# Optimization experiments

Measured on AMD Instinct MI355X. Metric: run time of the kernel, lower is better.

The kernel has to match this reference:

```python
"""Hybrid bidirectional encoder trunk (DEPTH layers) applied to two request batches with shared weights.

Each layer: sandwich RMSNorm around (a) a parallel-head-group token mixer and (b) a convolutional gated MLP.
The token mixer uses one combined input projection whose columns are split between
  group A: LongNet-style dilated sliding-window softmax attention, branches (window, dilation) =
           (128,1), (512,4), (2048,16), bidirectional, T5 relative-position bias shared by all layers,
           branch outputs merged by their softmax denominators;
  group B: bidirectional gated DeltaNet (chunked), centred short depthwise conv + SiLU on q/k/v,
           L2-normalised q/k, separate forward/backward decay and beta gates, gated RMSNorm output.
Group outputs are concatenated and sent through one output projection.

Inputs : x_prompt (BATCH, SEQ, D_MODEL), x_sample (DEC_BATCH, DEC_SEQ, D_MODEL), weights.
Outputs: (y_prompt (BATCH, SEQ, D_MODEL), y_sample (DEC_BATCH, DEC_SEQ, D_MODEL)).
"""
import math
import jax
import jax.numpy as jnp
from jax import lax

D_MODEL = 2048
BATCH = 8
SEQ = 4096
DEPTH = 4
DEC_BATCH = 4
DEC_SEQ = 8192

HEAD_DIM = 128
MIX_WIDTH = D_MODEL
ATTN_HEADS = MIX_WIDTH // (2 * HEAD_DIM)
ATTN_WIDTH = ATTN_HEADS * HEAD_DIM
DN_HEADS = (MIX_WIDTH - ATTN_WIDTH) // HEAD_DIM
DN_WIDTH = DN_HEADS * HEAD_DIM
DILATED_BRANCHES = ((128, 1), (512, 4), (2048, 16))
ATTN_BLOCK = 64
NUM_BUCKETS = 32
BUCKET_MAX_DISTANCE = 1024
SHORT_CONV = 3
DN_CHUNK = 64
FFN_CONV = 3
D_FF = 5632
EPS = 1e-6
NEG_INF = -1e30
SPLITS = (ATTN_WIDTH, 2 * ATTN_WIDTH, 3 * ATTN_WIDTH,
          3 * ATTN_WIDTH + 3 * DN_WIDTH,
          3 * ATTN_WIDTH + 4 * DN_WIDTH,
          3 * ATTN_WIDTH + 4 * DN_WIDTH + 2 * DN_HEADS)
IN_COLS = 3 * ATTN_WIDTH + 4 * DN_WIDTH + 4 * DN_HEADS


def rmsnorm(x, gain):
    x32 = x.astype(jnp.float32)
    y = x32 * lax.rsqrt(jnp.mean(x32 * x32, axis=-1, keepdims=True) + EPS)
    return (y * gain.astype(jnp.float32)).astype(x.dtype)


def l2norm(x):
    x32 = x.astype(jnp.float32)
    return x32 * lax.rsqrt(jnp.sum(x32 * x32, axis=-1, keepdims=True) + EPS)


def dwconv_centred(x, w, b=None):
    k = w.shape[0]
    p = k // 2
    s = x.shape[1]
    xp = jnp.pad(x, ((0, 0), (p, p), (0, 0)))
    out = xp[:, 0:s] * w[0]
    for i in range(1, k):
        out = out + xp[:, i:i + s] * w[i]
    if b is not None:
        out = out + b
    return out


def t5_bucket(rel):
    half = NUM_BUCKETS // 2
    max_exact = half // 2
    n = jnp.abs(rel)
    base = jnp.where(rel > 0, half, 0)
    nf = jnp.maximum(n, 1).astype(jnp.float32)
    large = max_exact + (jnp.log(nf / max_exact) / math.log(BUCKET_MAX_DISTANCE / max_exact)
                         * (half - max_exact)).astype(jnp.int32)
    large = jnp.minimum(large, half - 1)
    return base + jnp.where(n < max_exact, n, large)


def dilated_branch(q, k, v, window, dilation, rel_bias):
    b, s, h, dh = q.shape
    radius = window // (2 * dilation)
    blk = ATTN_BLOCK
    l = s // dilation
    nb = -(-l // blk)
    lp = nb * blk
    g = b * dilation

    def to_sub(t):
        x = t.shape[-1]
        return t.reshape(b, l, dilation, h, x).transpose(0, 2, 1, 3, 4).reshape(g, l, h, x)

    def from_sub(t):
        x = t.shape[-1]
        t = t.reshape(g, lp, h, x)[:, :l]
        return t.reshape(b, dilation, l, h, x).transpose(0, 2, 1, 3, 4).reshape(b, s, h, x)

    def key_blocks(t):
        tp = jnp.pad(to_sub(t), ((0, 0), (blk, lp - l + blk), (0, 0), (0, 0))).reshape(g, nb + 2, blk, h, dh)
        return jnp.concatenate([tp[:, :-2], tp[:, 1:-1], tp[:, 2:]], axis=2)

    qb = jnp.pad(to_sub(q), ((0, 0), (0, lp - l), (0, 0), (0, 0))).reshape(g, nb, blk, h, dh)
    kb = key_blocks(k)
    vb = key_blocks(v)
    logits = jnp.einsum('gnqhd,gnkhd->gnqhk', qb.astype(jnp.float32), kb.astype(jnp.float32))
    delta = jnp.arange(3 * blk)[None, :] - blk - jnp.arange(blk)[:, None]
    band = jnp.abs(delta) <= radius
    bias = jnp.take(rel_bias, t5_bucket(delta * dilation), axis=0).transpose(0, 2, 1)
    key_pos = jnp.arange(nb)[:, None] * blk + jnp.arange(3 * blk)[None, :] - blk
    valid = (key_pos >= 0) & (key_pos < l)
    mask = band[None, None, :, None, :] & valid[None, :, None, None, :]
    logits = jnp.where(mask, logits + bias[None, None].astype(jnp.float32), NEG_INF)
    m = jnp.max(logits, axis=-1, keepdims=True)
    p = jnp.exp(logits - m)
    den = jnp.sum(p, axis=-1, keepdims=True)
    o = jnp.einsum('gnqhk,gnkhd->gnqhd', p, vb.astype(jnp.float32))
    return from_sub(o), from_sub(m), from_sub(den)


def dilated_attention(q, k, v, rel_bias):
    outs = [dilated_branch(q, k, v, w, d, rel_bias) for (w, d) in DILATED_BRANCHES]
    m_all = jnp.max(jnp.stack([m for (_, m, _) in outs], axis=0), axis=0)
    num = jnp.zeros(q.shape, jnp.float32)
    den = jnp.zeros(q.shape[:-1] + (1,), jnp.float32)
    for (o, m, s) in outs:
        wgt = jnp.exp(m - m_all)
        num = num + wgt * o
        den = den + wgt * s
    return num / den


def gated_delta_chunked(q, k, v, g, beta):
    b, s, h, dk = q.shape
    dv = v.shape[-1]
    c = DN_CHUNK
    n = s // c

    def to_chunks(t):
        t = t.astype(jnp.float32).reshape((b, n, c) + t.shape[2:])
        return jnp.moveaxis(t, 2, 3)

    qc, kc, vc = to_chunks(q), to_chunks(k), to_chunks(v)
    gc = jnp.cumsum(to_chunks(g), axis=-1)
    bc = to_chunks(beta)
    idx = jnp.arange(c)
    incl = idx[:, None] >= idx[None, :]
    strict = idx[:, None] > idx[None, :]
    decay = jnp.exp(jnp.where(incl, gc[..., :, None] - gc[..., None, :], NEG_INF))
    kk = jnp.einsum('bnhid,bnhjd->bnhij', kc, kc)
    a_mat = jnp.where(strict, kk * decay * bc[..., :, None], 0.0) + jnp.eye(c, dtype=jnp.float32)
    u = lax.linalg.triangular_solve(a_mat, vc * bc[..., None], left_side=True, lower=True, unit_diagonal=True)
    w = lax.linalg.triangular_solve(a_mat, kc * (bc * jnp.exp(gc))[..., None], left_side=True, lower=True,
                                    unit_diagonal=True)
    qk = jnp.einsum('bnhid,bnhjd->bnhij', qc, kc) * decay
    q_dec = qc * jnp.exp(gc)[..., None]
    g_last = gc[..., -1]
    k_dec = kc * jnp.exp(g_last[..., None] - gc)[..., None]

    def step(state, xs):
        u_n, w_n, qk_n, qdec_n, kdec_n, glast_n = xs
        v_new = u_n - jnp.einsum('bhcd,bhde->bhce', w_n, state)
        o_n = jnp.einsum('bhcd,bhde->bhce', qdec_n, state) + jnp.einsum('bhij,bhje->bhie', qk_n, v_new)
        state = state * jnp.exp(glast_n)[..., None, None] + jnp.einsum('bhcd,bhce->bhde', kdec_n, v_new)
        return state, o_n

    xs = tuple(jnp.moveaxis(t, 1, 0) for t in (u, w, qk, q_dec, k_dec, g_last))
    state0 = jnp.zeros((b, h, dk, dv), jnp.float32)
    _, o = lax.scan(step, state0, xs)
    return jnp.swapaxes(jnp.moveaxis(o, 0, 1), 2, 3).reshape(b, s, h, dv)


def token_mixer(h, rel_bias, w_in, dn_conv_w, dn_a_log, dn_dt_bias, attn_out_gain, dn_out_gain, w_out):
    b, s, _ = h.shape
    proj = h @ w_in
    qa, ka, va, qkv_dn, z, beta_logit, a_logit = jnp.split(proj, SPLITS, axis=-1)
    heads = lambda t, nh: t.reshape(b, s, nh, HEAD_DIM)

    attn = dilated_attention(heads(qa, ATTN_HEADS) * (HEAD_DIM ** -0.5), heads(ka, ATTN_HEADS),
                             heads(va, ATTN_HEADS), rel_bias)
    attn = rmsnorm(attn, attn_out_gain)

    qkv_dn = jax.nn.silu(dwconv_centred(qkv_dn, dn_conv_w))
    qd, kd, vd = jnp.split(qkv_dn, 3, axis=-1)
    qd = l2norm(heads(qd, DN_HEADS)) * (HEAD_DIM ** -0.5)
    kd = l2norm(heads(kd, DN_HEADS))
    vd = heads(vd, DN_HEADS).astype(jnp.float32)
    beta = jax.nn.sigmoid(beta_logit.astype(jnp.float32)).reshape(b, s, 2, DN_HEADS)
    g = -jnp.exp(dn_a_log.astype(jnp.float32)) * jax.nn.softplus(
        a_logit.astype(jnp.float32).reshape(b, s, 2, DN_HEADS) + dn_dt_bias.astype(jnp.float32))
    flip = lambda t: jnp.flip(t, axis=1)
    o_fwd = gated_delta_chunked(qd, kd, vd, g[:, :, 0], beta[:, :, 0])
    o_bwd = flip(gated_delta_chunked(flip(qd), flip(kd), flip(vd), flip(g[:, :, 1]), flip(beta[:, :, 1])))
    dn = rmsnorm(o_fwd + o_bwd, dn_out_gain) * jax.nn.silu(heads(z, DN_HEADS).astype(jnp.float32))

    mix = jnp.concatenate([attn.reshape(b, s, ATTN_WIDTH), dn.reshape(b, s, DN_WIDTH)], axis=-1)
    return mix.astype(h.dtype) @ w_out


def conv_ffn(h, w_up, ffn_conv_w, ffn_conv_b, w_down):
    u = dwconv_centred(h @ w_up, ffn_conv_w, ffn_conv_b)
    gate, up = jnp.split(u, 2, axis=-1)
    return (jax.nn.silu(gate) * up) @ w_down


def trunk(x, rel_bias, norm_pre_mix, w_in, dn_conv_w, dn_a_log, dn_dt_bias, attn_out_gain, dn_out_gain,
          w_out, norm_post_mix, norm_pre_ffn, w_up, ffn_conv_w, ffn_conv_b, w_down, norm_post_ffn):
    for l in range(DEPTH):
        mixed = token_mixer(rmsnorm(x, norm_pre_mix[l]), rel_bias, w_in[l], dn_conv_w[l], dn_a_log[l],
                            dn_dt_bias[l], attn_out_gain[l], dn_out_gain[l], w_out[l])
        x = x + rmsnorm(mixed, norm_post_mix[l])
        f = conv_ffn(rmsnorm(x, norm_pre_ffn[l]), w_up[l], ffn_conv_w[l], ffn_conv_b[l], w_down[l])
        x = x + rmsnorm(f, norm_post_ffn[l])
    return x


def setup_inputs(seed: int = 0) -> dict:
    key = jax.random.key(seed)
    ks = jax.random.split(key, 20)
    f32 = jnp.float32
    nrm = lambda k, shape, scale: scale * jax.random.normal(k, shape, f32)
    gain = lambda k, shape: 1.0 + 0.05 * jax.random.normal(k, shape, f32)
    a_init = jax.random.uniform(ks[7], (DEPTH, 2, DN_HEADS), f32, 1.0, 16.0)
    dt = jnp.exp(jax.random.uniform(ks[8], (DEPTH, 2, DN_HEADS), f32, math.log(1e-3), math.log(1e-1)))
    return {
        'x_prompt': jax.random.normal(ks[0], (BATCH, SEQ, D_MODEL), f32),
        'x_sample': jax.random.normal(ks[1], (DEC_BATCH, DEC_SEQ, D_MODEL), f32),
        'rel_bias': nrm(ks[2], (NUM_BUCKETS, ATTN_HEADS), 0.5),
        'norm_pre_mix': gain(ks[3], (DEPTH, D_MODEL)),
        'w_in': nrm(ks[4], (DEPTH, D_MODEL, IN_COLS), D_MODEL ** -0.5),
        'dn_conv_w': nrm(ks[5], (DEPTH, SHORT_CONV, 3 * DN_WIDTH), SHORT_CONV ** -0.5),
        'dn_a_log': jnp.log(a_init),
        'dn_dt_bias': dt + jnp.log(-jnp.expm1(-dt)),
        'attn_out_gain': gain(ks[9], (DEPTH, HEAD_DIM)),
        'dn_out_gain': gain(ks[10], (DEPTH, HEAD_DIM)),
        'w_out': nrm(ks[11], (DEPTH, MIX_WIDTH, D_MODEL), MIX_WIDTH ** -0.5),
        'norm_post_mix': gain(ks[12], (DEPTH, D_MODEL)),
        'norm_pre_ffn': gain(ks[13], (DEPTH, D_MODEL)),
        'w_up': nrm(ks[14], (DEPTH, D_MODEL, 2 * D_FF), D_MODEL ** -0.5),
        'ffn_conv_w': nrm(ks[15], (DEPTH, FFN_CONV, 2 * D_FF), FFN_CONV ** -0.5),
        'ffn_conv_b': nrm(ks[16], (DEPTH, 2 * D_FF), 0.02),
        'w_down': nrm(ks[17], (DEPTH, D_FF, D_MODEL), D_FF ** -0.5),
        'norm_post_ffn': gain(ks[18], (DEPTH, D_MODEL)),
    }


def reference(x_prompt, x_sample, rel_bias, norm_pre_mix, w_in, dn_conv_w, dn_a_log, dn_dt_bias,
              attn_out_gain, dn_out_gain, w_out, norm_post_mix, norm_pre_ffn, w_up, ffn_conv_w, ffn_conv_b,
              w_down, norm_post_ffn):
    y_prompt = trunk(x_prompt, rel_bias, norm_pre_mix, w_in, dn_conv_w, dn_a_log, dn_dt_bias, attn_out_gain,
                     dn_out_gain, w_out, norm_post_mix, norm_pre_ffn, w_up, ffn_conv_w, ffn_conv_b, w_down,
                     norm_post_ffn)
    y_sample = trunk(x_sample, rel_bias, norm_pre_mix, w_in, dn_conv_w, dn_a_log, dn_dt_bias, attn_out_gain,
                     dn_out_gain, w_out, norm_post_mix, norm_pre_ffn, w_up, ffn_conv_w, ffn_conv_b, w_down,
                     norm_post_ffn)
    return (y_prompt, y_sample)
```

## Files before the change

### kernel.hip

```cpp
#include <hip/hip_runtime.h>
#include <cstdio>
#include <cstdint>
namespace pg8 {
#define PG8_LAS __attribute__((address_space(3)))
typedef unsigned short bf16_t;
typedef short bf16x8 __attribute__((ext_vector_type(8)));
typedef float f32x4 __attribute__((ext_vector_type(4)));
typedef unsigned u32x4 __attribute__((ext_vector_type(4)));
constexpr int BM = 256, BK = 64, HALF = 128, HTB = HALF * BK * 2  , STAGE_BYTES = 8 * HTB, NXCD = 8, WGM = 4;

__host__ __device__ __forceinline__ int lds_byte(int r, int c) { const int st = (r >> 4) * 2 + (c >> 5), rr = r & 15, cc = c & 31, ob = rr * 64 + cc * 2; return st * 1024 + (ob ^ (((ob >> 9) & 1) << 5)); }
__host__ __device__ __forceinline__ void stage_rc(int b, int& R, int& C) { const int st = b / 1024, sb = b % 1024, swz = sb ^ (((sb >> 9) & 1) << 5); R = (st >> 1) * 16 + swz / 64; C = (st & 1) * 32 + (swz % 64) / 2; }
__host__ __device__ __forceinline__ int perm32(int rho) { const int n = rho >> 4, i = rho & 15; return 8 * (i >> 2) + 4 * n + (i & 3); }

struct Unit { int pm, pn; };
struct Gemm { const bf16_t* A; const bf16_t* Bt; int M, N, K; };

struct StaticOrder {
    int nM, nN, nwg, G, c, wgm;
    __host__ __device__ void init(int M, int N, int G_, int c_, int wgm_ = WGM) { nM = M / BM; nN = N / BM; nwg = nM * nN; G = G_; c = c_; wgm = wgm_; }
    __host__ __device__ bool next(int i, Unit& u) const {
        const long L = (long)i * G + c; if (L >= nwg) return false;
        int wgid = (int)L; { const int q = nwg / NXCD, r = nwg % NXCD, xcd = wgid % NXCD, off = wgid / NXCD; wgid = (xcd < r ? xcd * (q + 1) : r * (q + 1) + (xcd - r) * q) + off; }
        const int nig = wgm * nN, gid = wgid / nig, fm = gid * wgm, gsz = (nM - fm) < wgm ? (nM - fm) : wgm;
        u.pm = fm + ((wgid % nig) % gsz); u.pn = (wgid % nig) / gsz; return true;
    }
    __device__ __forceinline__ void a_ready(const Unit&) const {}
    __device__ __forceinline__ void done(const Unit&) const {}
};
__device__ __forceinline__ unsigned cvt_pk_bf16(float lo, float hi) { unsigned r; asm volatile("v_cvt_pk_bf16_f32 %0, %1, %2" : "=v"(r) : "v"(lo), "v"(hi)); return r; }
struct EpiRoute {
    static constexpr bool PERM = true, AFTER_DRAIN = false;
    bf16_t* d0; bf16_t* d1; bf16_t* d2; float* gates;
    int ld0, ld1, ld2, t1, t2, t3;
    __device__ __forceinline__ void operator()(const f32x4 (&acc)[2][2][4][2], const Unit& u, int wr, int wc, int fr, int fq) const {
        const int row0 = u.pm * BM + wr * 64 + fr;
        if (u.pn >= t3) {
            if (wc == 0) {
#pragma unroll
                for (int ai = 0; ai < 2; ++ai)
#pragma unroll
                    for (int m = 0; m < 4; ++m) { float* rowp = gates + (size_t)(row0 + ai * HALF + m * 16) * 32 + 8 * fq;
                        *(f32x4*)(rowp) = acc[ai][0][m][0]; *(f32x4*)(rowp + 4) = acc[ai][0][m][1]; }
            }
            return;
        }
        bf16_t* base; int ldc, colt;
        if (u.pn < t1) { base = d0; ldc = ld0; colt = u.pn * BM; }
        else if (u.pn < t2) { base = d1; ldc = ld1; colt = (u.pn - t1) * BM; }
        else { base = d2; ldc = ld2; colt = (u.pn - t2) * BM; }
        const int col0 = colt + wc * 32 + 8 * fq;
#pragma unroll
        for (int ai = 0; ai < 2; ++ai)
#pragma unroll
            for (int m = 0; m < 4; ++m) { bf16_t* rowp = base + (size_t)(row0 + ai * HALF + m * 16) * ldc + col0;
#pragma unroll
                for (int bj = 0; bj < 2; ++bj) { const f32x4 v0 = acc[ai][bj][m][0], v1 = acc[ai][bj][m][1];
                    u32x4 w; w.x = cvt_pk_bf16(v0[0], v0[1]); w.y = cvt_pk_bf16(v0[2], v0[3]); w.z = cvt_pk_bf16(v1[0], v1[1]); w.w = cvt_pk_bf16(v1[2], v1[3]);
                    *(u32x4*)(rowp + bj * HALF) = w; } }
    }
};

constexpr int E_DFF = 5632, E_NUP = 11264;
__device__ __forceinline__ float dpp_ror1(float x) { return __builtin_bit_cast(float, __builtin_amdgcn_mov_dpp(__builtin_bit_cast(int, x), 0x121, 0xf, 0xf, true)); }
__device__ __forceinline__ float dpp_rol1(float x) { return __builtin_bit_cast(float, __builtin_amdgcn_mov_dpp(__builtin_bit_cast(int, x), 0x12F, 0xf, 0xf, true)); }
typedef unsigned u32x2 __attribute__((ext_vector_type(2)));
struct EpiGate {
    static constexpr bool PERM = true, AFTER_DRAIN = false;
    bf16_t* GA; bf16_t* EDGE; const float* cw; const float* cb;
    __device__ __forceinline__ void operator()(const f32x4 (&acc)[2][2][4][2], const Unit& u, int wr, int wc, int fr, int fq) const {
        const int rowb = u.pm * BM + wr * 64;
        f32x4 WT[2][8];
#pragma unroll
        for (int n = 0; n < 2; ++n) {
            const int ch0 = u.pn * 128 + wc * 32 + fq * 8 + n * 4;
            WT[n][0] = *(const f32x4*)(cw + ch0); WT[n][1] = *(const f32x4*)(cw + E_NUP + ch0); WT[n][2] = *(const f32x4*)(cw + 2 * E_NUP + ch0);
            WT[n][3] = *(const f32x4*)(cw + E_DFF + ch0); WT[n][4] = *(const f32x4*)(cw + E_NUP + E_DFF + ch0); WT[n][5] = *(const f32x4*)(cw + 2 * E_NUP + E_DFF + ch0);
            WT[n][6] = *(const f32x4*)(cb + ch0); WT[n][7] = *(const f32x4*)(cb + E_DFF + ch0);
        }
#pragma unroll
        for (int n = 0; n < 2; ++n) {
            const int ch0 = u.pn * 128 + wc * 32 + fq * 8 + n * 4;
            const f32x4 wg0 = WT[n][0], wg1 = WT[n][1], wg2 = WT[n][2], wu0 = WT[n][3], wu1 = WT[n][4], wu2 = WT[n][5], bg = WT[n][6], bu = WT[n][7];
#pragma unroll
            for (int ai = 0; ai < 2; ++ai) {
                const int blk = (rowb + ai * HALF) >> 6;
#pragma unroll
                for (int m = 0; m < 4; ++m) {
                    const f32x4 cg = acc[ai][0][m][n], cu = acc[ai][1][m][n];
                    float o[4];
#pragma unroll
                    for (int i = 0; i < 4; ++i) {
                        const float sgp = (m > 0 && fr == 15) ? acc[ai][0][m > 0 ? m - 1 : 0][n][i] : cg[i], sup = (m > 0 && fr == 15) ? acc[ai][1][m > 0 ? m - 1 : 0][n][i] : cu[i];
                        const float sgn = (m < 3 && fr == 0) ? acc[ai][0][m < 3 ? m + 1 : 3][n][i] : cg[i], sun = (m < 3 && fr == 0) ? acc[ai][1][m < 3 ? m + 1 : 3][n][i] : cu[i];
                        const float pg = dpp_ror1(sgp), pu = dpp_ror1(sup), ng = dpp_rol1(sgn), nu = dpp_rol1(sun);
                        const float g = wg0[i] * pg + wg1[i] * cg[i] + wg2[i] * ng + bg[i];
                        const float uu = wu0[i] * pu + wu1[i] * cu[i] + wu2[i] * nu + bu[i];
                        o[i] = g * __builtin_amdgcn_rcpf(1.f + __expf(-g)) * uu;
                    }
                    const bool edge = (m == 0 && fr == 0) || (m == 3 && fr == 15);
                    if (!edge) { u32x2 w; w.x = cvt_pk_bf16(o[0], o[1]); w.y = cvt_pk_bf16(o[2], o[3]); *(u32x2*)(GA + (size_t)(rowb + ai * HALF + m * 16 + fr) * E_DFF + ch0) = w; }
                    if (m == 0 && fr < 2) { bf16_t* ep = EDGE + ((size_t)blk * 4 + fr) * E_NUP + ch0;
                        u32x2 w; w.x = cvt_pk_bf16(cg[0], cg[1]); w.y = cvt_pk_bf16(cg[2], cg[3]); *(u32x2*)ep = w; w.x = cvt_pk_bf16(cu[0], cu[1]); w.y = cvt_pk_bf16(cu[2], cu[3]); *(u32x2*)(ep + E_DFF) = w; }
                    if (m == 3 && fr >= 14) { bf16_t* ep = EDGE + ((size_t)blk * 4 + 2 + (fr - 14)) * E_NUP + ch0;
                        u32x2 w; w.x = cvt_pk_bf16(cg[0], cg[1]); w.y = cvt_pk_bf16(cg[2], cg[3]); *(u32x2*)ep = w; w.x = cvt_pk_bf16(cu[0], cu[1]); w.y = cvt_pk_bf16(cu[2], cu[3]); *(u32x2*)(ep + E_DFF) = w; }
                }
            }
        }
    }
};
template <class Epi, class Sched, bool ALIGN_EPI = false, bool SP2 = false>
__device__ __forceinline__ void gemm_phase(PG8_LAS unsigned char* lds, const Gemm g, const Sched& S, const Epi& E) {
    int tid_ = threadIdx.x; asm volatile("" : "+v"(tid_));
    const int tid = tid_, wid = __builtin_amdgcn_readfirstlane(tid >> 6), lane = tid & 63, wr = wid >> 2, wc = wid & 3, fr = lane & 15, fq = lane >> 4;
    const int K = g.K, nt = K / BK;
    unsigned voffA[2], voffB[2];
#pragma unroll
    for (int i = 0; i < 2; ++i) { int R, C; stage_rc(tid * 16 + i * 8192, R, C); const int Rb = Epi::PERM ? ((R & ~31) + perm32(R & 31)) : R;
        voffA[i] = (unsigned)(R * K + C) * 2u; voffB[i] = (unsigned)(Rb * K + C) * 2u; }
    const size_t kstep = (size_t)(BK * 2);
    const size_t hstep = (size_t)HALF * K * 2;
    const size_t tstep = 2 * hstep;
    const unsigned ldsw = (unsigned)wid * 1024u;
    const int aoff = lds_byte(wr * 64 + fr, fq * 8), boff = lds_byte(wc * 32 + fr, fq * 8);
#define PG8_SA(b, h) (((b) * 2 + (h)) * HTB)
#define PG8_SB(b, h) ((4 + (b) * 2 + (h)) * HTB)
#define PG8_STAGE(bufoff, gbase, voff) do { _Pragma("unroll") for (int _i = 0; _i < 2; ++_i) \
        __builtin_amdgcn_global_load_lds((const unsigned*)((const char*)(gbase) + (voff)[_i]), (PG8_LAS unsigned*)(lds + (bufoff) + ldsw + _i * 8192), 16, 0, 0); } while (0)
#define PG8_LDA(dst, b, h) do { _Pragma("unroll") for (int m = 0; m < 4; ++m) _Pragma("unroll") for (int k = 0; k < 2; ++k) dst[m][k] = *(const PG8_LAS bf16x8*)(lds + PG8_SA(b, h) + aoff + m * 2048 + k * 1024); } while (0)
#define PG8_LDB(dst, b, h) do { _Pragma("unroll") for (int n = 0; n < 2; ++n) _Pragma("unroll") for (int k = 0; k < 2; ++k) dst[n][k] = *(const PG8_LAS bf16x8*)(lds + PG8_SB(b, h) + boff + n * 2048 + k * 1024); } while (0)
#define PG8_MMA(ai, bj, At, Bt) do { __builtin_amdgcn_s_setprio(1); _Pragma("unroll") for (int m = 0; m < 4; ++m) _Pragma("unroll") for (int n = 0; n < 2; ++n) _Pragma("unroll") for (int k = 0; k < 2; ++k) \
        acc[ai][bj][m][n] = __builtin_amdgcn_mfma_f32_16x16x32_bf16(Bt[n][k], At[m][k], acc[ai][bj][m][n], 0, 0, 0); __builtin_amdgcn_s_setprio(0); } while (0)
#define PG8_WAIT_V(n) asm volatile("s_waitcnt vmcnt(" #n ")" ::: "memory")
#define PG8_WAIT_L(n) asm volatile("s_waitcnt lgkmcnt(" #n ")" ::: "memory")
#define PG8_BAR __builtin_amdgcn_s_barrier()
#define PG8_SCHED __builtin_amdgcn_sched_barrier(0)
    Unit cur, nxt; int ui = 0;
    if (!S.next(0, cur)) return;
    f32x4 acc[2][2][4][2];
#pragma unroll
    for (int a = 0; a < 2; ++a)
#pragma unroll
        for (int b = 0; b < 2; ++b)
#pragma unroll
            for (int m = 0; m < 4; ++m)
#pragma unroll
                for (int n = 0; n < 2; ++n) acc[a][b][m][n] = (f32x4){0.f, 0.f, 0.f, 0.f};
    bf16x8 At[4][2], B0[2][2], B1[2][2];
    const char* cA = (const char*)g.A + (size_t)cur.pm * tstep; const char* cB = (const char*)g.Bt + (size_t)cur.pn * tstep;
    S.a_ready(cur);
    if constexpr (SP2) {
        PG8_STAGE(PG8_SB(0, 0), cB, voffB); PG8_STAGE(PG8_SB(0, 1), cB + hstep, voffB); PG8_STAGE(PG8_SA(0, 0), cA, voffA); PG8_STAGE(PG8_SA(0, 1), cA + hstep, voffA);
        if (wr == 1) PG8_BAR;
        PG8_WAIT_V(2); PG8_BAR;
        PG8_STAGE(PG8_SB(1, 0), cB + kstep, voffB); PG8_STAGE(PG8_SA(1, 0), cA + kstep, voffA); PG8_STAGE(PG8_SB(1, 1), cB + hstep + kstep, voffB);
        PG8_WAIT_V(6); PG8_BAR;
    } else {
        PG8_STAGE(PG8_SB(0, 0), cB, voffB); PG8_STAGE(PG8_SA(0, 0), cA, voffA); PG8_STAGE(PG8_SB(0, 1), cB + hstep, voffB); PG8_STAGE(PG8_SA(0, 1), cA + hstep, voffA);
        if (wr == 1) PG8_BAR;
        PG8_WAIT_V(4); PG8_BAR;
        PG8_STAGE(PG8_SB(1, 0), cB + kstep, voffB); PG8_STAGE(PG8_SA(1, 0), cA + kstep, voffA); PG8_STAGE(PG8_SB(1, 1), cB + hstep + kstep, voffB);
        PG8_WAIT_V(6); PG8_BAR;
    }
    for (;;) {
        const bool has_next = S.next(ui + 1, nxt);
        const char* nA = has_next ? (const char*)g.A + (size_t)nxt.pm * tstep : cA; const char* nB = has_next ? (const char*)g.Bt + (size_t)nxt.pn * tstep : cB;
        for (int t = 0; t < nt; t += 2) {
            const bool last = (t == nt - 2);
            const char* a1 = cA + (size_t)(t + 1) * kstep;
            const char* a2 = last ? nA : cA + (size_t)(t + 2) * kstep; const char* b2 = last ? nB : cB + (size_t)(t + 2) * kstep;
            const char* a3 = a2 + kstep; const char* b3 = b2 + kstep;
            if (last && has_next) S.a_ready(nxt);
            if constexpr (SP2) {
            PG8_LDB(B0, 0, 0); PG8_LDB(B1, 0, 1); PG8_SCHED; PG8_LDA(At, 0, 0); PG8_STAGE(PG8_SA(1, 1), a1 + hstep, voffA);
            PG8_WAIT_V(8); PG8_WAIT_L(0); PG8_BAR; PG8_MMA(0, 0, At, B0); PG8_MMA(0, 1, At, B1); PG8_BAR; PG8_SCHED;
            PG8_LDA(At, 0, 1); PG8_STAGE(PG8_SB(0, 0), b2, voffB); PG8_STAGE(PG8_SB(0, 1), b2 + hstep, voffB); PG8_STAGE(PG8_SA(0, 0), a2, voffA);
            PG8_WAIT_V(8); PG8_WAIT_L(0); PG8_BAR; PG8_MMA(1, 0, At, B0); PG8_MMA(1, 1, At, B1); PG8_BAR; PG8_SCHED;
            PG8_LDB(B0, 1, 0); PG8_LDB(B1, 1, 1); PG8_SCHED; PG8_LDA(At, 1, 0); PG8_STAGE(PG8_SA(0, 1), a2 + hstep, voffA);
            PG8_WAIT_V(8); PG8_WAIT_L(0); PG8_BAR; PG8_MMA(0, 0, At, B0); PG8_MMA(0, 1, At, B1); PG8_BAR; PG8_SCHED;
            PG8_LDA(At, 1, 1); PG8_STAGE(PG8_SB(1, 0), b3, voffB); PG8_STAGE(PG8_SB(1, 1), b3 + hstep, voffB); PG8_STAGE(PG8_SA(1, 0), a3, voffA);
            PG8_WAIT_V(8); PG8_WAIT_L(0); PG8_BAR; PG8_MMA(1, 0, At, B0); PG8_MMA(1, 1, At, B1); PG8_BAR; PG8_SCHED;
            } else {
            PG8_LDB(B0, 0, 0); PG8_SCHED; PG8_LDA(At, 0, 0); PG8_STAGE(PG8_SA(1, 1), a1 + hstep, voffA);
            PG8_WAIT_L(8); PG8_BAR; PG8_WAIT_L(0); PG8_MMA(0, 0, At, B0); PG8_BAR; PG8_SCHED;
            PG8_LDB(B1, 0, 1); PG8_STAGE(PG8_SB(0, 0), b2, voffB);
            PG8_BAR; PG8_WAIT_L(0); PG8_MMA(0, 1, At, B1); PG8_BAR;
            PG8_LDA(At, 0, 1); PG8_STAGE(PG8_SA(0, 0), a2, voffA);
            PG8_BAR; PG8_WAIT_L(0); PG8_MMA(1, 0, At, B0); PG8_BAR; PG8_SCHED;
            PG8_STAGE(PG8_SB(0, 1), b2 + hstep, voffB);
            PG8_WAIT_V(6); PG8_BAR; PG8_MMA(1, 1, At, B1); PG8_BAR;
            PG8_LDB(B0, 1, 0); PG8_SCHED; PG8_LDA(At, 1, 0); PG8_STAGE(PG8_SA(0, 1), a2 + hstep, voffA);
            PG8_WAIT_L(8); PG8_BAR; PG8_WAIT_L(0); PG8_MMA(0, 0, At, B0); PG8_BAR; PG8_SCHED;
            PG8_LDB(B1, 1, 1); PG8_STAGE(PG8_SB(1, 0), b3, voffB);
            PG8_BAR; PG8_WAIT_L(0); PG8_MMA(0, 1, At, B1); PG8_BAR;
            PG8_LDA(At, 1, 1); PG8_STAGE(PG8_SA(1, 0), a3, voffA);
            PG8_BAR; PG8_WAIT_L(0); PG8_MMA(1, 0, At, B0); PG8_BAR; PG8_SCHED;
            PG8_STAGE(PG8_SB(1, 1), b3 + hstep, voffB);
            PG8_WAIT_V(6); PG8_BAR; PG8_MMA(1, 1, At, B1); PG8_BAR;
            }
        }
        if constexpr (ALIGN_EPI) { if (wr == 0) PG8_BAR; }
        if constexpr (!Epi::AFTER_DRAIN) { E(acc, cur, wr, wc, fr, fq); S.done(cur); }
        if (!has_next) break;
#pragma unroll
        for (int a = 0; a < 2; ++a)
#pragma unroll
            for (int b = 0; b < 2; ++b)
#pragma unroll
                for (int m = 0; m < 4; ++m)
#pragma unroll
                    for (int n = 0; n < 2; ++n) acc[a][b][m][n] = (f32x4){0.f, 0.f, 0.f, 0.f};
        cur = nxt; cA = nA; cB = nB; ++ui;
        if constexpr (ALIGN_EPI) { if (wr == 1) PG8_BAR; }
    }
    PG8_WAIT_V(0);
    if constexpr (!ALIGN_EPI) { if (wr == 0) PG8_BAR; }
    PG8_BAR;
    if constexpr (Epi::AFTER_DRAIN) { E.fused(acc, cur, wr, wc, fr, fq, lds, wid, lane); S.done(cur); }
#undef PG8_SA
#undef PG8_SB
#undef PG8_STAGE
#undef PG8_LDA
#undef PG8_LDB
#undef PG8_MMA
#undef PG8_WAIT_V
#undef PG8_WAIT_L
#undef PG8_BAR
#undef PG8_SCHED
}
}
#define LAS __attribute__((address_space(3)))
#define XB_TMO      128
#define XB_XCNT(j)  (256  + 64 * (j))
#define XB_XSUB(j)  (1280 + 64 * (j))
#define XB_XGEN(j)  (2304 + 64 * (j))
#define XB_TOP      3328
#define XB_TOPGEN   3392
#define XCD_BAR_WORDS 3456
#define XB_SPIN_CAP (1u << 18)

__device__ __forceinline__ unsigned xb_ld(unsigned* p)              { return __hip_atomic_load(p, __ATOMIC_RELAXED, __HIP_MEMORY_SCOPE_AGENT); }
__device__ __forceinline__ unsigned xb_add(unsigned* p, unsigned v) { return __hip_atomic_fetch_add(p, v, __ATOMIC_RELAXED, __HIP_MEMORY_SCOPE_AGENT); }
__device__ __forceinline__ unsigned xb_xcc_id() { return (unsigned)__builtin_amdgcn_s_getreg((3 << 11) | 20) & 0xFu; }
#define XB_SPIN(cond, bar) do { unsigned _sp = 0; while (cond) { __builtin_amdgcn_s_sleep(1); \
    if ((++_sp & 255u) == 0u) { if (xb_ld(&(bar)[XB_TMO])) break; if (_sp > XB_SPIN_CAP) { atomicAdd(&(bar)[XB_TMO], 1u); break; } } } } while (0)

struct XcdBarrier {
    unsigned* bar; unsigned x;
    volatile LAS unsigned* st;
};

__device__ __forceinline__ XcdBarrier xcd_barrier_post(unsigned* bar, volatile LAS unsigned* st) {
    XcdBarrier b; b.bar = bar; b.x = xb_xcc_id(); b.st = st;
    if (threadIdx.x == 0) (void)xb_add(&bar[XB_XCNT(b.x)], 1u);
    return b;
}
__device__ __forceinline__ void xcd_barrier_complete(unsigned* bar, unsigned x, unsigned& nloc, unsigned& nx) {
    const unsigned G = gridDim.x * gridDim.y * gridDim.z;
    unsigned sum, cnt, mine, sp = 0u;
    for (;;) {
        sum = 0u; cnt = 0u; mine = 0u;
#pragma unroll
        for (unsigned j = 0; j < 16; ++j) { const unsigned c = xb_ld(&bar[XB_XCNT(j)]); sum += c; cnt += (c > 0u) ? 1u : 0u; mine = (j == x) ? c : mine; }
        if (sum == G) break;
        __builtin_amdgcn_s_sleep(1);
        if ((++sp & 255u) == 0u) { if (xb_ld(&bar[XB_TMO])) break; if (sp > XB_SPIN_CAP) { atomicAdd(&bar[XB_TMO], 1u); break; } }
    }
    nloc = mine > 0u ? mine : 1u; nx = cnt > 0u ? cnt : 1u;
}

__device__ __forceinline__ void xcd_barrier(const XcdBarrier& b) {
    asm volatile("s_waitcnt vmcnt(0)" ::: "memory");
    __syncthreads();
    if (threadIdx.x == 0) {
        unsigned* bar = b.bar;
        __builtin_amdgcn_s_waitcnt(0);
        unsigned nloc = b.st[0], nx = b.st[1];
        if (nloc == 0u) { xcd_barrier_complete(bar, b.x, nloc, nx); b.st[0] = nloc; b.st[1] = nx; }
        const unsigned old = xb_add(&bar[XB_XSUB(b.x)], 1u);
        const unsigned gen = old / nloc;
        if (old + 1u == (gen + 1u) * nloc) {
            __builtin_amdgcn_fence(__ATOMIC_RELEASE, "agent");
            asm volatile("s_waitcnt vmcnt(0)" ::: "memory");
            const unsigned og = xb_add(&bar[XB_TOP], 1u);
            const unsigned tg = og / nx;
            if (og + 1u == (tg + 1u) * nx) xb_add(&bar[XB_TOPGEN], 1u);
            else XB_SPIN(xb_ld(&bar[XB_TOPGEN]) == tg, bar);
            __builtin_amdgcn_fence(__ATOMIC_ACQUIRE, "agent");
            xb_add(&bar[XB_XGEN(b.x)], 1u);
            asm volatile("s_waitcnt vmcnt(0)" ::: "memory");
        } else {
            XB_SPIN(xb_ld(&bar[XB_XGEN(b.x)]) == gen, bar);
            __builtin_amdgcn_fence(__ATOMIC_ACQUIRE, "agent");
            asm volatile("s_waitcnt vmcnt(0)" ::: "memory");
        }
    }
    __syncthreads();
}
constexpr int DM = 2048, DEPTH = 4, NH = 8, HD = 128, DFF = 5632, NUP = 2 * DFF;
constexpr int INC = 7200, INP = 7424;
constexpr int TG = 65536, NGRP = 1, THALF = 32768;
#define EPS (oc(1e-6f))
constexpr int NWAVES = 8, NTHR = 512;
constexpr size_t MiB = 1u << 20;
constexpr size_t WS_CTL = 0, CTL_ZERO_BYTES = 64 * 1024;
constexpr size_t WS_BIAS = 512 * 1024;
constexpr size_t WS_WIN = 1 * MiB, WS_WOUT = 30 * MiB, WS_WUP = 38 * MiB, WS_WDN = 82 * MiB;
constexpr size_t WS_H = 104 * MiB;
constexpr size_t WS_QKVA = 360 * MiB;
constexpr size_t WS_QKVD = 744 * MiB;
constexpr size_t WS_Z = 1128 * MiB;
constexpr size_t WS_GATES = 1256 * MiB;
constexpr size_t WS_BG = 1264 * MiB;
constexpr size_t WS_QKVN = 1272 * MiB;
constexpr size_t WS_OF = 1656 * MiB, WS_OB = 1784 * MiB;
constexpr size_t WS_MIX = WS_QKVN;
constexpr size_t WS_MIXED = WS_QKVA;
constexpr size_t WS_ATTP = WS_QKVD;
constexpr size_t WS_ATTML = 1912 * MiB;
constexpr size_t WS_GACT = 360 * MiB;
constexpr size_t WS_EDGE = 1128 * MiB;
constexpr size_t WS_F = 1272 * MiB;
__host__ __device__ __forceinline__ constexpr size_t ws_h(int) { return WS_H; }
constexpr size_t WS_SC = 1924 * MiB;
constexpr size_t WS_END = 1936 * MiB;
constexpr int CW_BAR = 1024;
constexpr int CW_ATTQ = 8192;
constexpr int RING_BYTES = 131072, LDS_BYTES = 163840, MISC_OFF = LDS_BYTES - 512;

#define GAS __attribute__((address_space(1)))
typedef unsigned short bf16;
typedef unsigned v4u __attribute__((ext_vector_type(4)));
typedef unsigned v2u __attribute__((ext_vector_type(2)));
typedef float f32x4 __attribute__((ext_vector_type(4)));
#define DI __device__ __forceinline__
DI int otid() { int t = threadIdx.x; asm volatile("" : "+v"(t)); return t; }
DI int obid() { int b = blockIdx.x; asm volatile("" : "+s"(b)); return b; }
DI float oc(float c) { asm volatile("" : "+v"(c)); return c; }
DI float shx(float v, int m) { return __builtin_bit_cast(float, __builtin_amdgcn_ds_bpermute(((otid() & 63) ^ m) << 2, __builtin_bit_cast(int, v))); }
DI void dma16(const void* g, LAS void* l) {
    asm volatile("s_mov_b32 m0, %1\n\ts_nop 0\n\tglobal_load_lds_dwordx4 %0, off" :: "v"(g), "s"((unsigned)(size_t)l) : "memory", "m0"); }
DI void dma16s(const void* sbase, unsigned voff, LAS void* l) {
    asm volatile("s_mov_b32 m0, %2\n\ts_nop 0\n\tglobal_load_lds_dwordx4 %0, %1" :: "v"(voff), "s"(sbase), "s"((unsigned)(size_t)l) : "memory", "m0"); }
template <int N> DI float row_ror(float x) { return __builtin_bit_cast(float, __builtin_amdgcn_mov_dpp(__builtin_bit_cast(int, x), 0x120 + N, 0xf, 0xf, true)); }
DI float xr_max(float x) {
    auto s = __builtin_amdgcn_permlane16_swap(__builtin_bit_cast(unsigned, x), __builtin_bit_cast(unsigned, x), false, false);
    x = fmaxf(__builtin_bit_cast(float, s[0]), __builtin_bit_cast(float, s[1]));
    auto t = __builtin_amdgcn_permlane32_swap(__builtin_bit_cast(unsigned, x), __builtin_bit_cast(unsigned, x), false, false);
    return fmaxf(__builtin_bit_cast(float, t[0]), __builtin_bit_cast(float, t[1])); }
DI float xr_sum(float x) {
    auto s = __builtin_amdgcn_permlane16_swap(__builtin_bit_cast(unsigned, x), __builtin_bit_cast(unsigned, x), false, false);
    x = __builtin_bit_cast(float, s[0]) + __builtin_bit_cast(float, s[1]);
    auto t = __builtin_amdgcn_permlane32_swap(__builtin_bit_cast(unsigned, x), __builtin_bit_cast(unsigned, x), false, false);
    return __builtin_bit_cast(float, t[0]) + __builtin_bit_cast(float, t[1]); }
DI float bf2f(unsigned v) { return __uint_as_float(v << 16); }
DI float bflo(unsigned w) { return __uint_as_float(w << 16); }
DI float bfhi(unsigned w) { return __uint_as_float(w & 0xffff0000u); }
typedef __bf16 bf16x2v __attribute__((ext_vector_type(2)));
typedef float f32x2v __attribute__((ext_vector_type(2)));
DI unsigned cvtpk(float lo, float hi) { return __builtin_bit_cast(unsigned, __builtin_convertvector((f32x2v){lo, hi}, bf16x2v)); }
DI unsigned pk2(float lo, float hi) { return cvtpk(lo, hi); }
DI unsigned f2bf(float f) { return cvtpk(f, 0.f) & 0xffffu; }
DI float wave_sum(float v) {
#pragma unroll
    for (int o = 1; o < 64; o <<= 1) v += shx(v, o);
    return v;
}
DI float siluf(float x) { return x / (1.f + __expf(-x)); }
DI size_t grow(int, int r) { return (size_t)r; }
DI void seq_of(int r, int& s0, int& L) { if (r < 32768) { s0 = r & ~4095; L = 4096; } else { s0 = 32768 + ((r - 32768) & ~8191); L = 8192; } }

struct Args { const float* in[18]; float* out; unsigned char* ws; int s_lo, s_hi; };
typedef const __attribute__((address_space(4))) Args CArgs;

DI void ph_bias(const float* rel_bias, float* tab) {
    const int i = obid() * NTHR + otid();
    if (i < 3 * 129 * 8) {
        const int br = i / (129 * 8), h = (i / 129) & 7, j = i % 129 - 64, d = br == 0 ? 1 : (br == 1 ? 4 : 16);
        const int rel = j * d, n = rel < 0 ? -rel : rel, base = rel > 0 ? 16 : 0;
        const float nf = (float)(n > 1 ? n : 1);
        int large = 8 + (int)(__builtin_amdgcn_logf(nf * 0.125f) * oc(8.f / 7.f)); large = large < 15 ? large : 15;
        const int bucket = base + (n < 8 ? n : large);
        tab[i] = rel_bias[bucket * 8 + h];
    }
}
DI void transpose_item(const float* W, int K, int N, bf16* WT, LAS float* scr, int item, int lane, int nscale, float scale, bool gatemap = false) {
    const int nblk = N / 32, kb = item / nblk, nb = item % nblk, k0 = 64 * kb, n0 = 32 * nb;
    int d0 = n0; if (gatemap) { const int ch = n0 >= DFF ? n0 - DFF : n0; d0 = 256 * (ch >> 7) + (n0 >= DFF ? 128 : 0) + (ch & 127); }
    const float sc = (n0 < nscale) ? scale : 1.f;
#pragma unroll 8
    for (int i = 0; i < 32; ++i) { const int kk = 2 * i + (lane >> 5); scr[kk * 33 + (lane & 31)] = W[(size_t)(k0 + kk) * N + n0 + (lane & 31)] * sc; }
    asm volatile("s_waitcnt lgkmcnt(0)" ::: "memory");
    const int c = lane & 7;
#pragma unroll
    for (int j = 0; j < 4; ++j) { const int n = (lane >> 3) + 8 * j; const LAS float* s = scr + (8 * c) * 33 + n;
        v4u o; o.x = pk2(s[0 * 33], s[1 * 33]); o.y = pk2(s[2 * 33], s[3 * 33]); o.z = pk2(s[4 * 33], s[5 * 33]); o.w = pk2(s[6 * 33], s[7 * 33]);
        *(v4u*)(WT + (size_t)(d0 + n) * K + k0 + 8 * c) = o; }
    asm volatile("s_waitcnt lgkmcnt(0)" ::: "memory");
}
DI void ph_weights(CArgs& a, int l, LAS unsigned char* lds) {
    const int tid = otid(), lane = tid & 63, wave = __builtin_amdgcn_readfirstlane(tid >> 6);
    LAS float* scr = (LAS float*)(lds + wave * 16384);
    const int gw = obid() * NWAVES + wave, NGW = gridDim.x * NWAVES;
    const float* Win = a.in[4] + (size_t)l * DM * INC; const float* Wout = a.in[10] + (size_t)l * DM * DM;
    const float* Wup = a.in[13] + (size_t)l * DM * NUP; const float* Wdn = a.in[16] + (size_t)l * DFF * DM;
    bf16* Tin = (bf16*)(a.ws + WS_WIN); bf16* Tout = (bf16*)(a.ws + WS_WOUT); bf16* Tup = (bf16*)(a.ws + WS_WUP); bf16* Tdn = (bf16*)(a.ws + WS_WDN);
    constexpr int I_IN = (DM / 64) * (INC / 32), I_OUT = (DM / 64) * (DM / 32), I_UP = (DM / 64) * (NUP / 32), I_DN = (DFF / 64) * (DM / 32);
    for (int it = gw; it < I_IN + I_OUT + I_UP + I_DN; it += NGW) {
        int r = it;
        if (r < I_IN) { transpose_item(Win, DM, INC, Tin, scr, r, lane, 1024, oc(0.08838834764831845f)); continue; } r -= I_IN;
        if (r < I_OUT) { transpose_item(Wout, DM, DM, Tout, scr, r, lane, 0, 1.f); continue; } r -= I_OUT;
        if (r < I_UP) { transpose_item(Wup, DM, NUP, Tup, scr, r, lane, 0, 1.f, true); continue; } r -= I_UP;
        transpose_item(Wdn, DFF, DM, Tdn, scr, r, lane, 0, 1.f);
    }
    v4u* z = (v4u*)(Tin + (size_t)INC * DM); const int nz = (INP - INC) * DM / 8;
    const unsigned z0 = (unsigned)otid() >> 31;
    for (int i = obid() * NTHR + tid; i < nz; i += gridDim.x * NTHR) z[i] = (v4u){z0, z0, z0, z0};
}
DI void load_xrow(CArgs& a, int l, size_t R, int lane, f32x4 (&v)[8]) {
    if (l == 0) { const f32x4* x = (const f32x4*)((int)R < 32768 ? a.in[0] + R * DM : a.in[1] + (R - 32768) * DM);
#pragma unroll
        for (int j = 0; j < 8; ++j) v[j] = x[lane + 64 * j]; }
    else { const v2u* x = (const v2u*)(a.out + R * DM);
#pragma unroll
        for (int j = 0; j < 8; ++j) { const v2u w = x[lane + 64 * j]; v[j] = (f32x4){bflo(w.x), bfhi(w.x), bflo(w.y), bfhi(w.y)}; } }
}
DI float sumsq8(const f32x4 (&v)[8]) { float s = 0.f;
#pragma unroll
    for (int j = 0; j < 8; ++j) s += (v[j].x * v[j].x + v[j].y * v[j].y) + (v[j].z * v[j].z + v[j].w * v[j].w);
    return s; }
DI void cvt_row(const v2u (&w)[8], f32x4 (&v)[8]) {
#pragma unroll
    for (int j = 0; j < 8; ++j) v[j] = (f32x4){bflo(w[j].x), bfhi(w[j].x), bflo(w[j].y), bfhi(w[j].y)}; }
DI void ld_row_bf16(const bf16* rowp, int lane, v2u (&w)[8]) { const v2u* p = (const v2u*)rowp;
#pragma unroll
    for (int j = 0; j < 8; ++j) w[j] = __builtin_nontemporal_load(p + lane + 64 * j); }
DI void st_row_bf16(bf16* rowp, int lane, const f32x4 (&v)[8], float sc, const f32x4* gain) { v2u* o = (v2u*)rowp;
#pragma unroll
    for (int j = 0; j < 8; ++j) { const f32x4 gg = gain[lane + 64 * j]; v2u w; w.x = cvtpk(v[j].x * sc * gg.x, v[j].y * sc * gg.y); w.y = cvtpk(v[j].z * sc * gg.z, v[j].w * sc * gg.w); o[lane + 64 * j] = w; } }
DI void ph_prenorm(CArgs& a, int l, int g) {
    const int lane = otid() & 63, wave = __builtin_amdgcn_readfirstlane(otid() >> 6), gw = obid() * NWAVES + wave, NGW = gridDim.x * NWAVES;
    const f32x4* gain = (const f32x4*)(a.in[3] + (size_t)l * DM); bf16* H = (bf16*)(a.ws + ws_h(g));
    for (int r = gw; r < TG; r += 2 * NGW) {
        const int r1 = r + NGW;
        f32x4 va[8], vb[8]; load_xrow(a, l, grow(g, r), lane, va); load_xrow(a, l, grow(g, r1), lane, vb);
        st_row_bf16(H + (size_t)r * DM, lane, va, rsqrtf(wave_sum(sumsq8(va)) * (1.f / DM) + EPS), gain);
        st_row_bf16(H + (size_t)r1 * DM, lane, vb, rsqrtf(wave_sum(sumsq8(vb)) * (1.f / DM) + EPS), gain);
    }
}
template <int PV> DI void postmix_row(CArgs& a, int g, int r, size_t R, int lane, const v2u (&mw)[8], f32x4 (&x)[8], const f32x4* g1, const f32x4* g2) {
    f32x4 v[8]; cvt_row(mw, v);
    const float rinv = rsqrtf(wave_sum(sumsq8(v)) * (1.f / DM) + EPS);
    v2u* xo = PV ? (v2u*)((bf16*)(a.ws + WS_QKVN) + R * DM) : (v2u*)(a.out + R * DM);
#pragma unroll
    for (int j = 0; j < 8; ++j) { const f32x4 gg = g1[lane + 64 * j]; x[j] = x[j] + v[j] * rinv * gg; v2u w; w.x = cvtpk(x[j].x, x[j].y); w.y = cvtpk(x[j].z, x[j].w); xo[lane + 64 * j] = w; }
    st_row_bf16((bf16*)(a.ws + (PV ? WS_QKVD : ws_h(g))) + (size_t)r * DM, lane, x, rsqrtf(wave_sum(sumsq8(x)) * (1.f / DM) + EPS), g2);
}
template <int PV> DI void ph_postmix(CArgs& a, int l, int g) {
    const int lane = otid() & 63, wave = __builtin_amdgcn_readfirstlane(otid() >> 6), gw = obid() * NWAVES + wave, NGW = gridDim.x * NWAVES;
    const f32x4* g1 = (const f32x4*)(a.in[11] + (size_t)l * DM); const f32x4* g2 = (const f32x4*)(a.in[12] + (size_t)l * DM);
    const bf16* MX = (const bf16*)(a.ws + WS_MIXED);
    for (int rr = gw; rr < TG; rr += 2 * NGW) {
        const int r = TG - 1 - rr, r1 = r - NGW; const size_t R = grow(g, r), R1 = grow(g, r1);
        v2u ma[8], mb[8]; f32x4 xa[8], xb[8];
        ld_row_bf16(MX + (size_t)r * DM, lane, ma); load_xrow(a, l, R, lane, xa); ld_row_bf16(MX + (size_t)r1 * DM, lane, mb); load_xrow(a, l, R1, lane, xb);
        postmix_row<PV>(a, g, r, R, lane, ma, xa, g1, g2); postmix_row<PV>(a, g, r1, R1, lane, mb, xb, g1, g2);
    }
}
template <int PV> DI void postffn_row(CArgs& a, int l, int g, int r, size_t R, int lane, const v2u (&fw)[8], const v2u (&xw)[8], const f32x4* g1) {
    f32x4 v[8], x[8]; cvt_row(fw, v); cvt_row(xw, x);
    const float rinv = rsqrtf(wave_sum(sumsq8(v)) * (1.f / DM) + EPS);
#pragma unroll
    for (int j = 0; j < 8; ++j) { const f32x4 gg = g1[lane + 64 * j]; v[j] = x[j] + v[j] * rinv * gg; }
    if (l == DEPTH - 1) { f32x4* xo = PV ? (f32x4*)((float*)(a.ws + WS_QKVA) + R * DM) : (f32x4*)(a.out + R * DM);
#pragma unroll
        for (int j = 0; j < 8; ++j) xo[lane + 64 * j] = v[j]; }
    else { v2u* xo = PV ? (v2u*)((bf16*)(a.ws + WS_QKVA) + R * DM) : (v2u*)(a.out + R * DM);
#pragma unroll
        for (int j = 0; j < 8; ++j) { v2u w; w.x = cvtpk(v[j].x, v[j].y); w.y = cvtpk(v[j].z, v[j].w); xo[lane + 64 * j] = w; }
        st_row_bf16((bf16*)(a.ws + (PV ? WS_QKVD : ws_h(g))) + (size_t)r * DM, lane, v, rsqrtf(wave_sum(sumsq8(v)) * (1.f / DM) + EPS), (const f32x4*)(a.in[3] + (size_t)(l + 1) * DM)); }
}
template <int PV> DI void ph_postffn(CArgs& a, int l, int g) {
    const int lane = otid() & 63, wave = __builtin_amdgcn_readfirstlane(otid() >> 6), gw = obid() * NWAVES + wave, NGW = gridDim.x * NWAVES;
    const f32x4* g1 = (const f32x4*)(a.in[17] + (size_t)l * DM); const bf16* FB = (const bf16*)(a.ws + WS_F);
    for (int rr = gw; rr < TG; rr += 4 * NGW) {
        const int r = TG - 1 - rr, r1 = r - NGW, r2 = r - 2 * NGW, r3 = r - 3 * NGW; const size_t R = grow(g, r), R1 = grow(g, r1), R2 = grow(g, r2), R3 = grow(g, r3);
        v2u fa[8], fb[8], fc[8], fd[8], xa[8], xb[8], xc[8], xd[8];
        ld_row_bf16(FB + (size_t)r * DM, lane, fa); ld_row_bf16((const bf16*)(a.out + R * DM), lane, xa); ld_row_bf16(FB + (size_t)r1 * DM, lane, fb); ld_row_bf16((const bf16*)(a.out + R1 * DM), lane, xb);
        ld_row_bf16(FB + (size_t)r2 * DM, lane, fc); ld_row_bf16((const bf16*)(a.out + R2 * DM), lane, xc); ld_row_bf16(FB + (size_t)r3 * DM, lane, fd); ld_row_bf16((const bf16*)(a.out + R3 * DM), lane, xd);
        postffn_row<PV>(a, l, g, r, R, lane, fa, xa, g1); postffn_row<PV>(a, l, g, r1, R1, lane, fb, xb, g1); postffn_row<PV>(a, l, g, r2, R2, lane, fc, xc, g1); postffn_row<PV>(a, l, g, r3, R3, lane, fd, xd, g1);
    }
}
DI void ph_attn_simple(CArgs& a, int l) {
    const int lane = otid() & 63, wave = __builtin_amdgcn_readfirstlane(otid() >> 6), gw = obid() * NWAVES + wave, NGW = gridDim.x * NWAVES;
    const int ks = lane >> 4, dg = lane & 15;
    const bf16* QA = (const bf16*)(a.ws + WS_QKVA); bf16* MIX = (bf16*)(a.ws + WS_MIX);
    const float* tab = (const float*)(a.ws + WS_BIAS); const float* gain = a.in[8] + (size_t)l * HD;
    float gn[8];
#pragma unroll
    for (int i = 0; i < 8; ++i) gn[i] = gain[dg * 8 + i];
    for (int task = gw; task < TG * NH; task += NGW) {
        const int r = task >> 3, h = task & 7; int s0, L; seq_of(r, s0, L); const int p = r - s0;
        float q[8]; { const v4u w = *(const v4u*)(QA + (size_t)r * 3072 + h * HD + dg * 8);
            q[0] = bflo(w.x); q[1] = bfhi(w.x); q[2] = bflo(w.y); q[3] = bfhi(w.y); q[4] = bflo(w.z); q[5] = bfhi(w.z); q[6] = bflo(w.w); q[7] = bfhi(w.w); }
        float m = -1e30f, den = 0.f, o[8];
#pragma unroll
        for (int i = 0; i < 8; ++i) o[i] = 0.f;
        for (int br = 0; br < 3; ++br) {
            const int d = br == 0 ? 1 : (br == 1 ? 4 : 16);
            for (int it = 0; it < 33; ++it) {
                const int j = -64 + 4 * it + ks, pos = p + j * d;
                const bool valid = (j <= 64) && pos >= 0 && pos < L;
                float part = 0.f; const bf16* krow = QA + (size_t)(s0 + (valid ? pos : p)) * 3072 + h * HD + dg * 8;
                if (valid) { const v4u w = *(const v4u*)(krow + 1024);
                    part = q[0] * bflo(w.x) + q[1] * bfhi(w.x) + q[2] * bflo(w.y) + q[3] * bfhi(w.y) + q[4] * bflo(w.z) + q[5] * bfhi(w.z) + q[6] * bflo(w.w) + q[7] * bfhi(w.w); }
                part += shx(part, 1); part += shx(part, 2); part += shx(part, 4); part += shx(part, 8);
                if (valid) {
                    const float s = part + tab[(br * 8 + h) * 129 + (j + 64)];
                    const float mn = fmaxf(m, s), sc = __expf(m - mn), pw = __expf(s - mn);
                    const v4u w = *(const v4u*)(krow + 2048);
                    den = den * sc + pw; m = mn;
                    o[0] = o[0] * sc + pw * bflo(w.x); o[1] = o[1] * sc + pw * bfhi(w.x); o[2] = o[2] * sc + pw * bflo(w.y); o[3] = o[3] * sc + pw * bfhi(w.y);
                    o[4] = o[4] * sc + pw * bflo(w.z); o[5] = o[5] * sc + pw * bfhi(w.z); o[6] = o[6] * sc + pw * bflo(w.w); o[7] = o[7] * sc + pw * bfhi(w.w);
                }
            }
        }
        float ma = fmaxf(m, shx(m, 16)); ma = fmaxf(ma, shx(ma, 32));
        const float wg = __expf(m - ma);
        den *= wg; den += shx(den, 16); den += shx(den, 32);
        const float inv = 1.f / den; float ss = 0.f;
#pragma unroll
        for (int i = 0; i < 8; ++i) { float v = o[i] * wg; v += shx(v, 16); v += shx(v, 32); o[i] = v * inv; ss += o[i] * o[i]; }
        ss += shx(ss, 1); ss += shx(ss, 2); ss += shx(ss, 4); ss += shx(ss, 8);
        const float rinv = rsqrtf(ss * (1.f / HD) + EPS);
        if (ks == 0) { v4u w; w.x = pk2(o[0] * rinv * gn[0], o[1] * rinv * gn[1]); w.y = pk2(o[2] * rinv * gn[2], o[3] * rinv * gn[3]);
            w.z = pk2(o[4] * rinv * gn[4], o[5] * rinv * gn[5]); w.w = pk2(o[6] * rinv * gn[6], o[7] * rinv * gn[7]);
            *(v4u*)(MIX + (size_t)r * DM + h * HD + dg * 8) = w; }
    }
}

typedef short bf16x8 __attribute__((ext_vector_type(8)));
typedef short s16x4 __attribute__((ext_vector_type(4)));
typedef float f32x16 __attribute__((ext_vector_type(16)));
#define MFMA16(a, b, c) __builtin_amdgcn_mfma_f32_16x16x32_bf16((a), (b), (c), 0, 0, 0)
#define MFMA32(a, b, c) __builtin_amdgcn_mfma_f32_32x32x16_bf16((a), (b), (c), 0, 0, 0)
constexpr int VP = 272;
constexpr int ATT_WAVE_LDS = 32 * VP + 576;
DI void ph_attn_mfma(CArgs& a, LAS unsigned char* lds) {
    const int lane = otid() & 63, wave = __builtin_amdgcn_readfirstlane(otid() >> 6), gw = obid() * NWAVES + wave, NGW = gridDim.x * NWAVES;
    const int h5 = lane >> 5, ql = lane & 31;
    const bf16* QA = (const bf16*)(a.ws + WS_QKVA);
    const float* tab = (const float*)(a.ws + WS_BIAS);
    LAS unsigned char* vl = lds + wave * ATT_WAVE_LDS; LAS float* bl = (LAS float*)(vl + 32 * VP);
    const int i16 = lane & 15, q4 = i16 >> 2, p4 = i16 & 3, blk = (lane >> 4) & 1;
    for (int task = gw; task < 3 * 8192; task += NGW) {
        const int br = task >> 13, rem = task & 8191, h = rem >> 10, bidx = rem & 1023;
        const int d = br == 0 ? 1 : (br == 1 ? 4 : 16);
        int s0, L, within; if (bidx < 512) { s0 = (bidx >> 7) * 4096; L = 4096; within = bidx & 127; } else { s0 = 16384 + ((bidx - 512) >> 8) * 8192; L = 8192; within = (bidx - 512) & 255; }
        const int nsub = L / d, nqb = nsub >> 5, res = within / nqb, qb = within % nqb;
        for (int i = lane; i < 129; i += 64) bl[i] = tab[(br * 8 + h) * 129 + i];
        const bf16* base = QA + (size_t)(s0 + res) * 3072 + h * HD + 8 * h5;
        bf16x8 qf[8];
        { const bf16* qp = base + (size_t)(32 * qb + ql) * d * 3072;
#pragma unroll
          for (int ks = 0; ks < 8; ++ks) qf[ks] = *(const bf16x8*)(qp + 16 * ks); }
        f32x16 S[5];
#pragma unroll
        for (int kb = 0; kb < 5; ++kb) {
#pragma unroll
            for (int i = 0; i < 16; ++i) S[kb][i] = 0.f;
            const int mk0 = 32 * (qb + kb - 2);
            if (mk0 >= 0 && mk0 < nsub) {
                const bf16* kp = base + 1024 + (size_t)(mk0 + ql) * d * 3072;
                bf16x8 kf[8];
#pragma unroll
                for (int ks = 0; ks < 8; ++ks) kf[ks] = *(const bf16x8*)(kp + 16 * ks);
#pragma unroll
                for (int ks = 0; ks < 8; ++ks) S[kb] = MFMA32(kf[ks], qf[ks], S[kb]);
            }
        }
        float m = -1e30f;
#pragma unroll
        for (int kb = 0; kb < 5; ++kb) { const int mk0 = 32 * (qb + kb - 2); const bool bv = (mk0 >= 0 && mk0 < nsub);
#pragma unroll
            for (int i = 0; i < 16; ++i) { const int idx = 32 * kb + (i & 3) + 8 * (i >> 2) + 4 * h5 - ql; const bool ok = bv && idx >= 0 && idx <= 128;
                const float v = ok ? S[kb][i] + bl[ok ? idx : 0] : -1e30f; S[kb][i] = v; m = fmaxf(m, v); } }
        m = fmaxf(m, shx(m, 32));
        float den = 0.f;
#pragma unroll
        for (int kb = 0; kb < 5; ++kb)
#pragma unroll
            for (int i = 0; i < 16; ++i) { const float v = S[kb][i]; const float p = v > -1e29f ? __expf(v - m) : 0.f; S[kb][i] = p; den += p; }
        den += shx(den, 32);
        f32x16 O[4];
#pragma unroll
        for (int db = 0; db < 4; ++db)
#pragma unroll
            for (int i = 0; i < 16; ++i) O[db][i] = 0.f;
#pragma unroll
        for (int kb = 0; kb < 5; ++kb) {
            const int mk0 = 32 * (qb + kb - 2);
            if (mk0 >= 0 && mk0 < nsub) {
                v4u vr[8];
#pragma unroll
                for (int it = 0; it < 8; ++it) { const int row = 4 * it + (lane >> 4);
                    vr[it] = *(const v4u*)(QA + (size_t)(s0 + res + (size_t)(mk0 + row) * d) * 3072 + 2048 + h * HD + 8 * (lane & 15)); }
#pragma unroll
                for (int it = 0; it < 8; ++it) { const int row = 4 * it + (lane >> 4); *(LAS v4u*)(vl + row * VP + 16 * (lane & 15)) = vr[it]; }
#pragma unroll
                for (int s = 0; s < 2; ++s) {
                    v4u pw; pw.x = cvtpk(S[kb][8 * s + 0], S[kb][8 * s + 1]); pw.y = cvtpk(S[kb][8 * s + 2], S[kb][8 * s + 3]); pw.z = cvtpk(S[kb][8 * s + 4], S[kb][8 * s + 5]); pw.w = cvtpk(S[kb][8 * s + 6], S[kb][8 * s + 7]);
                    const bf16x8 pf = __builtin_bit_cast(bf16x8, pw);
#pragma unroll
                    for (int db = 0; db < 4; ++db) {
                        const s16x4 lo = __builtin_amdgcn_ds_read_tr16_b64_v4i16((LAS s16x4*)(vl + (16 * s + 4 * h5 + q4) * VP + (32 * db + 16 * blk + 4 * p4) * 2));
                        const s16x4 hi = __builtin_amdgcn_ds_read_tr16_b64_v4i16((LAS s16x4*)(vl + (16 * s + 8 + 4 * h5 + q4) * VP + (32 * db + 16 * blk + 4 * p4) * 2));
                        const bf16x8 vf = __builtin_shufflevector(lo, hi, 0, 1, 2, 3, 4, 5, 6, 7);
                        O[db] = MFMA32(vf, pf, O[db]);
                    }
                }
            }
        }
        const float inv = 1.f / den; const size_t row = (size_t)(s0 + res) + (size_t)(32 * qb + ql) * d;
        bf16* op = (bf16*)(a.ws + WS_ATTP) + ((size_t)br * TG + row) * 1024 + h * HD + 4 * h5;
#pragma unroll
        for (int db = 0; db < 4; ++db)
#pragma unroll
            for (int i4 = 0; i4 < 4; ++i4) { v2u w; w.x = cvtpk(O[db][4 * i4] * inv, O[db][4 * i4 + 1] * inv); w.y = cvtpk(O[db][4 * i4 + 2] * inv, O[db][4 * i4 + 3] * inv);
                *(v2u*)(op + 32 * db + 8 * i4) = w; }
        if (h5 == 0) { float* ml = (float*)(a.ws + WS_ATTML) + (((size_t)br * TG + row) * 8 + h) * 2; *(f32x2v*)ml = (f32x2v){m, den}; }
    }
}
DI bf16x8 pack8(const f32x4 lo, const f32x4 hi) { v4u p; p.x = cvtpk(lo[0], lo[1]); p.y = cvtpk(lo[2], lo[3]); p.z = cvtpk(hi[0], hi[1]); p.w = cvtpk(hi[2], hi[3]); return __builtin_bit_cast(bf16x8, p); }

struct AttnTile { int br, h, d, s0, nsub, res, mq0; };
DI AttnTile attn_decode(int tile) {
    AttnTile T; T.h = tile / 1536; int r = tile - T.h * 1536, L, within;
    if (r < 768) { const int sq = r / 96, rr = r - sq * 96; T.s0 = sq * 4096; L = 4096; T.br = rr >> 5; within = rr & 31; }
    else { r -= 768; const int sq = r / 192, rr = r - sq * 192; T.s0 = 32768 + sq * 8192; L = 8192; T.br = rr >> 6; within = rr & 63; }
    T.d = 1 << (2 * T.br);
    const int lgd = 2 * T.br, lgn = (L == 4096 ? 5 : 6) - lgd; T.nsub = L >> lgd; T.res = within >> lgn; T.mq0 = (within & ((1 << lgn) - 1)) << 7; return T;
}
constexpr int NATT = 3 * NH * (TG / 128);
template <int AV> DI void ph_attn2(CArgs& a, LAS unsigned char* lds, int l, int g, int qset = 0) {
    const int t = otid(), lane = t & 63, wave = __builtin_amdgcn_readfirstlane(t >> 6), ql = lane & 15, g4 = lane >> 4, q4 = ql >> 2, p4 = ql & 3;
    LAS unsigned char* Ki = lds; LAS unsigned char* Vi = lds + 65536;
    LAS float* bl0 = (LAS float*)(lds + 131072 + 1024); LAS float* bl12 = (LAS float*)(lds + 131072 + 4096 + 8 * 2048);
    LAS int* tqw = (LAS int*)(lds + 131072 + 512);
    int cur_h = -1;
    const unsigned dmaL0 = (unsigned)(((lane & 15) ^ (2 * g4)) * 16), dmaL1 = dmaL0 ^ 128u;
    unsigned kL[4], vL[8];
#pragma unroll
    for (int ks = 0; ks < 4; ++ks) kL[ks] = (unsigned)(ql * 256 + (((4 * ks + g4) ^ (2 * (ql & 7))) * 16));
    { const int vr = 4 * g4 + q4;
#pragma unroll
      for (int db = 0; db < 8; ++db) vL[db] = (unsigned)(vr * 256 + (((2 * db + (p4 >> 1)) ^ (2 * (vr & 7))) * 16) + 8 * (p4 & 1)); }
    const bf16* QA = (const bf16*)(a.ws + WS_QKVA); const float* tab = (const float*)(a.ws + WS_BIAS);
    unsigned* cntb = (unsigned*)(a.ws + WS_CTL) + CW_ATTQ + 64 * 8 * (qset * 8 + l * NGRP + g);
    const int xme = (int)(xb_xcc_id() & 7u);
    constexpr int NPAIR = NATT / 2, N8 = NPAIR / 8;
    int xq = 0;
#define ATT_FETCH(raw_, q_) do { q_ = xq < 8 ? xq : 7; raw_ = (int)__hip_atomic_fetch_add(cntb + 64 * ((xme + q_) & 7), 1u, __ATOMIC_RELAXED, __HIP_MEMORY_SCOPE_AGENT); } while (0)
    auto resolve = [&](int raw, int q) -> int {
        if (raw < N8) return ((xme + q) & 7) * N8 + raw;
        for (int qq = (xq > q + 1 ? xq : q + 1); qq < 8; ++qq) { const int i = (int)__hip_atomic_fetch_add(cntb + 64 * ((xme + qq) & 7), 1u, __ATOMIC_RELAXED, __HIP_MEMORY_SCOPE_AGENT); if (i < N8) { xq = qq; return ((xme + qq) & 7) * N8 + i; } }
        xq = 8; return NPAIR; };
    int nxt = 0, nxtq = 0;
    if (t == 0) { int r0_, q0_; ATT_FETCH(r0_, q0_); tqw[0] = resolve(r0_, q0_); ATT_FETCH(nxt, nxtq); }
    __syncthreads();
    int tile = 2 * tqw[0];
#define ATT_IMG(T_, sec_, cofs, dst, en) do { const unsigned char* gb_ = (const unsigned char*)(QA + (size_t)((T_).s0 + (T_).res) * 3072 + (T_).h * HD) + (cofs); \
        const int lgd_ = 2 * (T_).br, kofs_ = (T_).mq0 - 64 + ((sec_) ? 128 : 0), i0_ = ((sec_) ? 4 : 8) * wave; \
        if (!(((T_).mq0 < 64) || ((T_).mq0 + 192 > (T_).nsub))) { const unsigned lrow_ = (unsigned)(g4 * 6144) << lgd_; const unsigned l0_ = lrow_ + dmaL0, l1_ = lrow_ + dmaL1; \
            _Pragma("unroll") for (int u = 0; u < 8; ++u) { if (!(sec_) || u < 4) { const int i = i0_ + u; const unsigned ub_ = (unsigned)((kofs_ + 4 * i) * 6144) << lgd_; \
                if (en) dma16s(gb_, ((u & 1) ? l1_ : l0_) + ub_, (dst) + i * 1024); } } } \
        else { _Pragma("unroll") for (int u = 0; u < 8; ++u) { if (!(sec_) || u < 4) { const int i = i0_ + u; int m = kofs_ + 4 * i + g4; m = m < 0 ? 0 : (m > (T_).nsub - 1 ? (T_).nsub - 1 : m); \
                if (en) dma16s(gb_, ((unsigned)(m * 6144) << lgd_) + ((u & 1) ? dmaL1 : dmaL0), (dst) + i * 1024); } } } } while (0)
#define ATT_ISSUE_KQ(T_, qdst, sec_) do { ATT_IMG(T_, sec_, 2048, Ki, true); \
        const bf16* qp_ = QA + (size_t)((T_).s0 + (T_).res) * 3072 + (T_).h * HD + (size_t)((T_).mq0 + 16 * wave + ql) * (T_).d * 3072 + 8 * g4; \
        _Pragma("unroll") for (int ks = 0; ks < 4; ++ks) qdst[ks] = *(const bf16x8*)(qp_ + 32 * ks); } while (0)
    bf16x8 qf[4];
    if (tile < NATT) { const AttnTile T0 = attn_decode(tile); ATT_ISSUE_KQ(T0, qf, 0); }
    { unsigned* dmy = (unsigned*)(a.ws + WS_CTL + 768 * 1024) + t;
#pragma unroll
      for (int i = 0; i < 5; ++i) __builtin_nontemporal_store(0u, dmy + 512 * i); }
    while (tile < NATT) {
        const AttnTile T = attn_decode(tile);
        const int br = T.br, h = T.h, d = T.d, s0 = T.s0, nsub = T.nsub, res = T.res, mq0 = T.mq0;
        if (h != cur_h) { cur_h = h;
            for (int i = t; i < 3 * 4 * 192; i += NTHR) { const int b = i / 768, ii = i - b * 768, c = ii / 192, j = ii % 192, k = j + c - 16;
                (b == 0 ? bl0 : bl12 + (b - 1) * 768)[ii] = (k >= 0 && k < 129) ? tab[(b * 8 + h) * 129 + k] : -1e30f; } }
        const LAS float* bl = br == 0 ? bl0 : bl12 + (br - 1) * 768;
        const int sec = tile & 1;
        if (t == 0 && sec) tqw[1] = resolve(nxt, nxtq);
        const bf16* sbase = QA + (size_t)(s0 + res) * 3072 + h * HD;
        asm volatile("s_waitcnt vmcnt(5) lgkmcnt(0)" : "+v"(qf[0]), "+v"(qf[1]), "+v"(qf[2]), "+v"(qf[3]) :: "memory"); __builtin_amdgcn_s_barrier(); asm volatile("" ::: "memory");
        int nn2 = 0, nn2q = 0; if (t == 0 && sec) ATT_FETCH(nn2, nn2q);
        ATT_IMG(T, sec, 4096, Vi, !(AV & 16));
        const int ntile = sec ? 2 * tqw[1] : tile + 1;
        const int roff = sec ? 128 : 0;
        const bool edge_tile = (mq0 < 64) || (mq0 + 192 > nsub);
        const size_t qrow = (size_t)(s0 + res) + (size_t)(mq0 + 16 * wave + ql) * d;
        f32x4 S[9];
        bf16x8 ka[2][4];
#define LDK4(dst, kb) do { const unsigned rb_ = (unsigned)(((16 * (wave + (kb)) + roff) & 255) * 256); _Pragma("unroll") for (int ks = 0; ks < 4; ++ks) dst[ks] = *(const LAS bf16x8*)(Ki + rb_ + kL[ks]); } while (0)
        LDK4(ka[0], 0);
#pragma unroll
        for (int kb = 0; kb < 9; ++kb) {
            if (kb + 1 < 9) LDK4(ka[(kb + 1) & 1], kb + 1);
            __builtin_amdgcn_sched_barrier(0);
            S[kb] = (f32x4){0.f, 0.f, 0.f, 0.f};
#pragma unroll
            for (int ks = 0; ks < 4; ++ks) if (!(AV & 1)) S[kb] = MFMA16(ka[kb & 1][ks], qf[ks], S[kb]);
            __builtin_amdgcn_sched_barrier(0);
        }
#undef LDK4
        float mx = -1e30f;
        { const int a0 = 4 * g4 - ql + 16, c = a0 & 3;
          const LAS float* bc = bl + 192 * c + (a0 - c);
          if (!edge_tile) {
#pragma unroll
            for (int kb = 0; kb < 9; ++kb) {
              const f32x4 b4 = (AV & 8) ? (f32x4){0.f, 0.f, 0.f, 0.f} : *(const LAS f32x4*)(bc + 16 * kb);
#pragma unroll
              for (int i = 0; i < 4; ++i) { const float v = S[kb][i] + b4[i]; S[kb][i] = v; mx = fmaxf(mx, v); } }
          } else {
            const int lo = 64 - mq0 - 16 * wave - 4 * g4; const unsigned rng = (unsigned)(nsub - 1);
#pragma unroll
            for (int kb = 0; kb < 9; ++kb) {
              const f32x4 b4 = (AV & 8) ? (f32x4){0.f, 0.f, 0.f, 0.f} : *(const LAS f32x4*)(bc + 16 * kb);
#pragma unroll
              for (int i = 0; i < 4; ++i) { const float sb = S[kb][i] + b4[i]; const float v = ((unsigned)(16 * kb + i - lo) <= rng) ? sb : -1e30f; S[kb][i] = v; mx = fmaxf(mx, v); } }
          } }
        mx = xr_max(mx);
        float den = 0.f;
        { const float mxs = -mx * 1.44269504f;
#pragma unroll
          for (int kb = 0; kb < 9; ++kb)
#pragma unroll
            for (int i = 0; i < 4; ++i) { if (!(AV & 2)) { const float p = __builtin_amdgcn_exp2f(__builtin_fmaf(S[kb][i], 1.44269504f, mxs)); S[kb][i] = p; den += p; } else den += 1.f; } }
        den = xr_sum(den);
        asm volatile("s_waitcnt vmcnt(0) lgkmcnt(0)" ::: "memory"); __builtin_amdgcn_s_barrier(); asm volatile("" ::: "memory");
        if (!(AV & 16) && ntile < NATT) { const AttnTile Tn = attn_decode(ntile); ATT_ISSUE_KQ(Tn, qf, (ntile & 1)); }
        f32x4 O[8];
#pragma unroll
        for (int db = 0; db < 8; ++db) O[db] = (f32x4){0.f, 0.f, 0.f, 0.f};
        s16x4 va[2][16];
#define LDV16(dst, s) do { const unsigned blo_ = (unsigned)(((16 * (wave + 2 * (s)) + roff) & 255) * 256), bhi_ = (2 * (s) + 1 < 9) ? (unsigned)(((16 * (wave + 2 * (s) + 1) + roff) & 255) * 256) : blo_; \
            _Pragma("unroll") for (int db = 0; db < 8; ++db) { \
                dst[2 * db] = __builtin_amdgcn_ds_read_tr16_b64_v4i16((LAS s16x4*)(Vi + blo_ + vL[db])); \
                dst[2 * db + 1] = __builtin_amdgcn_ds_read_tr16_b64_v4i16((LAS s16x4*)(Vi + bhi_ + vL[db])); } } while (0)
        LDV16(va[0], 0);
#pragma unroll
        for (int s = 0; s < 5; ++s) {
            if (s + 1 < 5) LDV16(va[(s + 1) & 1], s + 1);
            __builtin_amdgcn_sched_barrier(0);
            const bf16x8 Pf = pack8(S[2 * s], (2 * s + 1 < 9) ? S[2 * s + 1] : (f32x4){0.f, 0.f, 0.f, 0.f});
#pragma unroll
            for (int db = 0; db < 8; ++db) if (!(AV & 4)) O[db] = MFMA16(__builtin_shufflevector(va[s & 1][2 * db], va[s & 1][2 * db + 1], 0, 1, 2, 3, 4, 5, 6, 7), Pf, O[db]);
            __builtin_amdgcn_sched_barrier(0);
        }
#undef LDV16
        const float inv = 1.f / den;
        { LAS unsigned char* st = lds + 131072 + 4096 + wave * 2048;
          const size_t qrow_s = (size_t)(s0 + res) + (size_t)(mq0 + 16 * wave + (lane >> 2)) * d;
          bf16* op = (bf16*)(a.ws + (AV ? WS_QKVN : WS_ATTP)) + ((size_t)br * TG + qrow_s) * 1024 + h * HD + (lane & 3) * 16;
#pragma unroll
          for (int hf = 0; hf < 2; ++hf) { if (AV & 32) { asm volatile("" :: "v"(O[4 * hf]), "v"(O[4 * hf + 1]), "v"(O[4 * hf + 2]), "v"(O[4 * hf + 3])); continue; }
#pragma unroll
              for (int db = 0; db < 4; ++db) { const f32x4 o = O[4 * hf + db]; *(LAS v2u*)(st + ql * 128 + (16 * db + 4 * g4) * 2) = (v2u){cvtpk(o[0] * inv, o[1] * inv), cvtpk(o[2] * inv, o[3] * inv)}; }
              const v4u w0 = *(const LAS v4u*)(st + (lane >> 2) * 128 + (lane & 3) * 32), w1 = *(const LAS v4u*)(st + (lane >> 2) * 128 + (lane & 3) * 32 + 16);
              *(v4u*)(op + 64 * hf) = w0; *(v4u*)(op + 64 * hf + 8) = w1;
          } }
        { float* ml = (float*)(a.ws + (AV ? WS_GATES : WS_ATTML)) + (((size_t)br * TG + qrow) * 8 + h) * 2; *(f32x2v*)ml = (f32x2v){mx, den}; }
        tile = ntile; if (sec) { nxt = nn2; nxtq = nn2q; }
    }
#undef ATT_ISSUE_KQ
#undef ATT_IMG
#undef ATT_FETCH
    asm volatile("s_waitcnt vmcnt(0) lgkmcnt(0)" ::: "memory"); __builtin_amdgcn_s_barrier(); asm volatile("" ::: "memory");
}
DI void ph_attn_merge(CArgs& a, int l) {
    const int lane = otid() & 63, wave = __builtin_amdgcn_readfirstlane(otid() >> 6), gw = obid() * NWAVES + wave, NGW = gridDim.x * NWAVES;
    const bf16* AP = (const bf16*)(a.ws + WS_ATTP); const float* ML = (const float*)(a.ws + WS_ATTML); bf16* MIX = (bf16*)(a.ws + WS_MIX);
    const float* gain = a.in[8] + (size_t)l * HD + (lane & 7) * 16;
    float gn[16];
#pragma unroll
    for (int i = 0; i < 16; ++i) gn[i] = gain[i];
    const int h = lane >> 3;
    for (int r0 = gw; r0 < TG; r0 += 2 * NGW) {
        v4u pw[2][3][2]; f32x2v mlv[2][3];
#pragma unroll
        for (int rr = 0; rr < 2; ++rr) { const int r = r0 + rr * NGW;
#pragma unroll
            for (int b = 0; b < 3; ++b) { mlv[rr][b] = *(const f32x2v*)(ML + (((size_t)b * TG + r) * 8 + h) * 2);
                pw[rr][b][0] = *(const v4u*)(AP + ((size_t)b * TG + r) * 1024 + lane * 16); pw[rr][b][1] = *(const v4u*)(AP + ((size_t)b * TG + r) * 1024 + lane * 16 + 8); } }
#pragma unroll
        for (int rr = 0; rr < 2; ++rr) { const int r = r0 + rr * NGW;
            const float ma = fmaxf(mlv[rr][0].x, fmaxf(mlv[rr][1].x, mlv[rr][2].x));
            float w[3], ws = 0.f;
#pragma unroll
            for (int b = 0; b < 3; ++b) { w[b] = __expf(mlv[rr][b].x - ma) * mlv[rr][b].y; ws += w[b]; }
            const float inv = 1.f / ws;
            float o[16];
#pragma unroll
            for (int i = 0; i < 16; ++i) o[i] = 0.f;
#pragma unroll
            for (int b = 0; b < 3; ++b) { const float wb = w[b] * inv;
#pragma unroll
                for (int hf = 0; hf < 2; ++hf) { const v4u f = pw[rr][b][hf]; const unsigned fw[4] = {f.x, f.y, f.z, f.w};
#pragma unroll
                    for (int k = 0; k < 4; ++k) { o[hf * 8 + 2 * k] += wb * bflo(fw[k]); o[hf * 8 + 2 * k + 1] += wb * bfhi(fw[k]); } } }
            float ss = 0.f;
#pragma unroll
            for (int i = 0; i < 16; ++i) ss += o[i] * o[i];
            ss += shx(ss, 1); ss += shx(ss, 2); ss += shx(ss, 4);
            const float rinv = rsqrtf(ss * (1.f / HD) + EPS);
            unsigned wv[8];
#pragma unroll
            for (int k = 0; k < 8; ++k) wv[k] = pk2(o[2 * k] * rinv * gn[2 * k], o[2 * k + 1] * rinv * gn[2 * k + 1]);
            *(v4u*)(MIX + (size_t)r * DM + lane * 16) = (v4u){wv[0], wv[1], wv[2], wv[3]};
            *(v4u*)(MIX + (size_t)r * DM + lane * 16 + 8) = (v4u){wv[4], wv[5], wv[6], wv[7]};
        }
    }
}
DI void ph_dn_prep(CArgs& a, int l) {
    const int lane = otid() & 63, wave = __builtin_amdgcn_readfirstlane(otid() >> 6), gw = obid() * NWAVES + wave, NGW = gridDim.x * NWAVES;
    const bf16* RAW = (const bf16*)(a.ws + WS_QKVD); bf16* QN = (bf16*)(a.ws + WS_QKVN);
    const float* cw = a.in[5] + (size_t)l * 3 * 3072;
    constexpr int RS = 32, NSTRIP = TG / RS;
    for (int task = gw; task < NSTRIP * 6; task += NGW) {
        const int strip = NSTRIP - 1 - task / 6, cgp = task % 6, c0 = cgp * 512 + lane * 8, which = c0 >> 10, r0 = strip * RS;
        int s0, L; seq_of(r0, s0, L);
        float w0[8], w1[8], w2[8];
#pragma unroll
        for (int i = 0; i < 8; ++i) { w0[i] = cw[c0 + i]; w1[i] = cw[3072 + c0 + i]; w2[i] = cw[6144 + c0 + i]; }
        const float qs = which == 0 ? oc(0.08838834764831845f) : 1.f;
        v4u prev = (v4u){0u, 0u, 0u, 0u}, cur;
        if (r0 > s0) prev = *(const v4u*)(RAW + (size_t)(r0 - 1) * 3072 + c0);
        cur = *(const v4u*)(RAW + (size_t)r0 * 3072 + c0);
        for (int rb = 0; rb < RS; rb += 8) {
            v4u nx[8];
#pragma unroll
            for (int k = 0; k < 8; ++k) { const int r = r0 + rb + k + 1; nx[k] = (r < s0 + L) ? *(const v4u*)(RAW + (size_t)r * 3072 + c0) : (v4u){0u, 0u, 0u, 0u}; }
#pragma unroll
            for (int k = 0; k < 8; ++k) {
                const unsigned a0[4] = {prev.x, prev.y, prev.z, prev.w}, a1[4] = {cur.x, cur.y, cur.z, cur.w}, a2[4] = {nx[k].x, nx[k].y, nx[k].z, nx[k].w};
                float y[8]; float ss = 0.f;
#pragma unroll
                for (int j = 0; j < 4; ++j) {
                    y[2 * j] = siluf(w0[2 * j] * bflo(a0[j]) + w1[2 * j] * bflo(a1[j]) + w2[2 * j] * bflo(a2[j]));
                    y[2 * j + 1] = siluf(w0[2 * j + 1] * bfhi(a0[j]) + w1[2 * j + 1] * bfhi(a1[j]) + w2[2 * j + 1] * bfhi(a2[j]));
                    ss += y[2 * j] * y[2 * j] + y[2 * j + 1] * y[2 * j + 1];
                }
                float sc = 1.f;
                if (which < 2) { ss += row_ror<8>(ss); ss += row_ror<4>(ss); ss += row_ror<2>(ss); ss += row_ror<1>(ss); sc = rsqrtf(ss + EPS) * qs; }
                *(v4u*)(QN + (size_t)(r0 + rb + k) * 3072 + c0) = (v4u){cvtpk(y[0] * sc, y[1] * sc), cvtpk(y[2] * sc, y[3] * sc), cvtpk(y[4] * sc, y[5] * sc), cvtpk(y[6] * sc, y[7] * sc)};
                prev = cur; cur = nx[k];
            }
        }
    }
    const float* GT = (const float*)(a.ws + WS_GATES); float* BG = (float*)(a.ws + WS_BG);
    const float* alog = a.in[6] + l * 16; const float* dtb = a.in[7] + l * 16;
    for (int i = obid() * NTHR + otid(); i < TG * 32; i += gridDim.x * NTHR) {
        const int c = i & 31; const float x = GT[i]; float y;
        if (c < 16) y = 1.f / (1.f + __expf(-x));
        else { const float t = x + dtb[c - 16]; const float sp = t > 20.f ? t : __builtin_amdgcn_logf(1.f + __expf(t)) * oc(0.69314718f); y = -__expf(alog[c - 16]) * sp; }
        BG[i] = y;
    }
}
DI void ph_dn_scan_simple(CArgs& a, LAS unsigned char* lds) {
    const int t = otid(), c = t & 127, kg = __builtin_amdgcn_readfirstlane(t >> 7);
    LAS float* kq = (LAS float*)lds;
    LAS float* red = (LAS float*)(lds + 2048);
    LAS float* red2 = (LAS float*)(lds + 2048 + 4096);
    const bf16* QN = (const bf16*)(a.ws + WS_QKVN); const float* BG = (const float*)(a.ws + WS_BG);
    for (int chain = obid(); chain < 96; chain += gridDim.x) {
        const int seq = chain >> 4, h = (chain >> 1) & 7, dir = chain & 1;
        const int s0 = seq < 4 ? seq * 4096 : 16384 + (seq - 4) * 8192, L = seq < 4 ? 4096 : 8192;
        bf16* O = (bf16*)(a.ws + (dir ? WS_OB : WS_OF));
        float S[32];
#pragma unroll
        for (int i = 0; i < 32; ++i) S[i] = 0.f;
        int row = s0 + (dir ? L - 1 : 0);
        float kq_r = 0.f, v_r, g_r, b_r;
        if (t < 256) kq_r = bf2f(QN[(size_t)row * 3072 + (t < 128 ? 1024 + h * HD + t : h * HD + (t - 128))]);
        v_r = bf2f(QN[(size_t)row * 3072 + 2048 + h * HD + c]); b_r = BG[(size_t)row * 32 + dir * 8 + h]; g_r = BG[(size_t)row * 32 + 16 + dir * 8 + h];
        int prow = row;
        for (int i = 0; i < L; ++i) {
            const int buf = i & 1; const int crow = row;
            if (t < 256) kq[buf * 256 + t] = kq_r;
            const float v = v_r, eg = __expf(g_r), beta = b_r;
            if (i + 1 < L) { row = s0 + (dir ? L - 2 - i : i + 1);
                if (t < 256) kq_r = bf2f(QN[(size_t)row * 3072 + (t < 128 ? 1024 + h * HD + t : h * HD + (t - 128))]);
                v_r = bf2f(QN[(size_t)row * 3072 + 2048 + h * HD + c]); b_r = BG[(size_t)row * 32 + dir * 8 + h]; g_r = BG[(size_t)row * 32 + 16 + dir * 8 + h]; }
            __syncthreads();
            if (i > 0 && kg == 0) { const LAS float* rr = red2 + (buf ^ 1) * 512; O[(size_t)prow * 1024 + h * HD + c] = (bf16)f2bf(rr[c] + rr[128 + c] + rr[256 + c] + rr[384 + c]); }
            const LAS float* kk = kq + buf * 256 + kg * 32; const LAS float* qq = kq + buf * 256 + 128 + kg * 32;
            float part = 0.f;
#pragma unroll
            for (int j = 0; j < 32; ++j) { S[j] *= eg; part += kk[j] * S[j]; }
            red[buf * 512 + kg * 128 + c] = part;
            __syncthreads();
            const LAS float* rr = red + buf * 512; const float tot = rr[c] + rr[128 + c] + rr[256 + c] + rr[384 + c];
            const float vn = beta * (v - tot); float op = 0.f;
#pragma unroll
            for (int j = 0; j < 32; ++j) { S[j] += kk[j] * vn; op += qq[j] * S[j]; }
            red2[buf * 512 + kg * 128 + c] = op;
            prow = crow;
        }
        __syncthreads();
        if (kg == 0) { const LAS float* rr = red2 + ((L - 1) & 1) * 512; O[(size_t)prow * 1024 + h * HD + c] = (bf16)f2bf(rr[c] + rr[128 + c] + rr[256 + c] + rr[384 + c]); }
        __syncthreads();
    }
}

constexpr int NITEM = (TG / 64) * NH * 2;
constexpr int TQ_ITEM = 3072;
__host__ __device__ constexpr int tri_off(int i) { return i == 0 ? 0 : 4 * (2 * ((i - 1) >> 2) * (((i - 1) >> 2) + 1) + ((i - 1) & 3) * (((i - 1) >> 2) + 1)); }
constexpr int SA_WAVE_LDS = 9216 + 4096 + 1024;
static_assert(8 * SA_WAVE_LDS <= MISC_OFF, "stage A LDS map");
DI f32x4 mm4(f32x4 acc, const f32x4 aop, const f32x4 x) {
#pragma unroll
    for (int e = 0; e < 4; ++e) acc = __builtin_amdgcn_mfma_f32_16x16x4f32(aop[e], x[e], acc, 0, 0, 0);
    return acc; }
DI void ph_dn_stageA(CArgs& a, LAS unsigned char* lds, int g) {
    const int lane = otid() & 63, wave = __builtin_amdgcn_readfirstlane(otid() >> 6), gw = obid() * NWAVES + wave, NGW = gridDim.x * NWAVES;
    LAS unsigned char* wl = lds + wave * SA_WAVE_LDS;
    LAS float* Ap = (LAS float*)wl; LAS unsigned short* stg = (LAS unsigned short*)wl; LAS float* Sb = (LAS float*)(wl + 9216);
    LAS float* sgcF = (LAS float*)(wl + 9216 + 4096); LAS float* sbtF = sgcF + 64; LAS float* sgcB = sgcF + 128; LAS float* sbtB = sgcF + 192;
    const bf16* QN = (const bf16*)(a.ws + WS_QKVN); const float* BG = (const float*)(a.ws + WS_BG);
    bf16* TQ = (bf16*)(a.ws + ws_h(g)); float* SC = (float*)(a.ws + WS_SC);
    for (int pair = gw; pair < NITEM / 2; pair += NGW) {
        const int h = pair & 7, row0 = (pair >> 3) * 64, itemF = pair * 2, itemB = pair * 2 + 1;
        int lo_ = lane; asm volatile("" : "+v"(lo_));
        const int n = lo_ & 15, g4 = lo_ >> 4;
        { const int rf = row0 + lane, rb = row0 + 63 - lane;
          const float gvF = BG[(size_t)rf * 32 + 16 + h], btF = BG[(size_t)rf * 32 + h], gvB = BG[(size_t)rb * 32 + 24 + h], btB = BG[(size_t)rb * 32 + 8 + h];
          float gcF = gvF, gcB = gvB;
#pragma unroll
          for (int off = 1; off < 64; off <<= 1) {
              const float tF = __builtin_bit_cast(float, __builtin_amdgcn_ds_bpermute(((lane - off) & 63) << 2, __builtin_bit_cast(int, gcF)));
              const float tB = __builtin_bit_cast(float, __builtin_amdgcn_ds_bpermute(((lane - off) & 63) << 2, __builtin_bit_cast(int, gcB)));
              if (lane >= off) { gcF += tF; gcB += tB; } }
          const float glF = __builtin_bit_cast(float, __builtin_amdgcn_readlane(__builtin_bit_cast(int, gcF), 63)), glB = __builtin_bit_cast(float, __builtin_amdgcn_readlane(__builtin_bit_cast(int, gcB), 63));
          sgcF[lane] = gcF; sbtF[lane] = btF; sgcB[lane] = gcB; sbtB[lane] = btB;
          float* scF = SC + (size_t)itemF * 192; scF[lane] = __expf(gcF); scF[64 + lane] = btF; scF[128 + lane] = __expf(glF - gcF);
          float* scB = SC + (size_t)itemB * 192; scB[lane] = __expf(gcB); scB[64 + lane] = btB; scB[128 + lane] = __expf(glB - gcB); }
        bf16x8 kf[4][4];
#pragma unroll
        for (int blk = 0; blk < 4; ++blk) { const int row = row0 + 16 * blk + n;
#pragma unroll
            for (int s = 0; s < 4; ++s) kf[blk][s] = *(const bf16x8*)(QN + (size_t)row * 3072 + 1024 + h * HD + 32 * s + 8 * g4); }
#pragma unroll
        for (int dirb = 0; dirb < 2; ++dirb) {
#pragma unroll
            for (int mb = 0; mb < 4; ++mb) {
                const int rb0 = 16 * mb + 4 * g4;
                const f32x4 gFr = *(const LAS f32x4*)(sgcF + rb0), bFr = *(const LAS f32x4*)(sbtF + rb0), gBr = *(const LAS f32x4*)(sgcB + 60 - rb0);
#pragma unroll
                for (int nb = 0; nb <= mb; ++nb) {
                    f32x4 c = (f32x4){0.f, 0.f, 0.f, 0.f};
#pragma unroll
                    for (int s = 0; s < 4; ++s) c = MFMA16(kf[mb][s], kf[nb][s], c);
                    const int cc = 16 * nb + n, ib = 63 - cc; const float gFc = sgcF[cc], gBc = sgcB[ib], bBc = sbtB[ib];
                    const int tob = tri_off(ib);
#pragma unroll
                    for (int i = 0; i < 4; ++i) { const int r = rb0 + i;
                        if (r > cc) { if (dirb == 0) Ap[tri_off(r) + cc] = c[i] * __expf(fminf(gFr[i] - gFc, 0.f)) * bFr[i];
                                      else Ap[tob + (63 - r)] = c[i] * __expf(fminf(gBc - gBr[3 - i], 0.f)) * bBc; } }
                }
            }
            int toA[4];
#pragma unroll
            for (int bi = 0; bi < 4; ++bi) toA[bi] = tri_off(16 * bi + n) + 4 * g4;
#define SA_LDA(bi, bk) (*(const LAS f32x4*)(Ap + toA[bi] + 16 * (bk)))
#define SA_STS(j, X) do { _Pragma("unroll") for (int e = 0; e < 4; ++e) Sb[256 * (j) + (4 * g4 + e) * 16 + n] = (X)[e]; } while (0)
#define SA_LDS(j) (*(const LAS f32x4*)(Sb + 256 * (j) + n * 16 + 4 * g4))
            f32x4 T[4][4];
            f32x4 Nop[4], Nr[4], X[4], P[4];
#pragma unroll
            for (int j = 0; j < 4; ++j) {
                const f32x4 raw = SA_LDA(j, j);
#pragma unroll
                for (int e = 0; e < 4; ++e) { Nop[j][e] = (4 * g4 + e < n) ? raw[e] : 0.f;
                    Nr[j][e] = (n < 4 * g4 + e) ? Ap[tri_off(16 * j + 4 * g4 + e) + 16 * j + n] : 0.f;
                    X[j][e] = ((n == 4 * g4 + e) ? 1.f : 0.f) - Nr[j][e]; }
                P[j] = mm4((f32x4){0.f, 0.f, 0.f, 0.f}, Nop[j], Nr[j]);
                SA_STS(j, P[j]);
            }
#pragma unroll
            for (int st = 0; st < 3; ++st)
#pragma unroll
                for (int j = 0; j < 4; ++j) {
                    const f32x4 pop = SA_LDS(j);
                    X[j] = mm4(X[j], pop, X[j]);
                    if (st < 2) { P[j] = mm4((f32x4){0.f, 0.f, 0.f, 0.f}, pop, P[j]); SA_STS(j, P[j]); }
                    else SA_STS(j, X[j]);
                }
#pragma unroll
            for (int j = 0; j < 4; ++j) T[j][j] = X[j];
#pragma unroll
            for (int d = 1; d < 4; ++d)
#pragma unroll
                for (int j = 0; j + d < 4; ++j) { const int bi = j + d;
                    f32x4 W = (f32x4){0.f, 0.f, 0.f, 0.f};
#pragma unroll
                    for (int k = j; k < bi; ++k) W = mm4(W, SA_LDA(bi, k), T[k][j]);
                    const f32x4 R = mm4((f32x4){0.f, 0.f, 0.f, 0.f}, SA_LDS(bi), W);
                    T[bi][j] = -R; }
#undef SA_LDA
#undef SA_STS
#undef SA_LDS
            asm volatile("" ::: "memory");
#pragma unroll
            for (int bi = 0; bi < 4; ++bi)
#pragma unroll
                for (int bj = 0; bj < 4; ++bj)
#pragma unroll
                    for (int e = 0; e < 4; ++e) stg[(16 * bi + 4 * g4 + e) * 72 + 16 * bj + n] = (bj <= bi) ? (unsigned short)f2bf(T[bi][bj][e]) : (unsigned short)0;
            const int item = dirb ? itemB : itemF;
#pragma unroll
            for (int it = 0; it < 6; ++it) { const int pc = it * 64 + lane, r = pc < 128 ? (pc >> 2) : 32 + ((pc - 128) >> 3), ch = pc < 128 ? (pc & 3) : ((pc - 128) & 7);
                const v4u v = *(const LAS v4u*)(wl + r * 144 + ch * 16); *(v4u*)(TQ + (size_t)item * TQ_ITEM + pc * 8) = v; }
            asm volatile("" ::: "memory");
        }
        {
            f32x4 pq[4][4];
#pragma unroll
            for (int half = 0; half < 2; ++half) {
                bf16x8 qf2[2][4];
#pragma unroll
                for (int b2 = 0; b2 < 2; ++b2) { const int row = row0 + 16 * (2 * half + b2) + n;
#pragma unroll
                    for (int s = 0; s < 4; ++s) qf2[b2][s] = *(const bf16x8*)(QN + (size_t)row * 3072 + h * HD + 32 * s + 8 * g4); }
#pragma unroll
                for (int b2 = 0; b2 < 2; ++b2)
#pragma unroll
                    for (int nb = 0; nb < 4; ++nb) { f32x4 c = (f32x4){0.f, 0.f, 0.f, 0.f};
#pragma unroll
                        for (int s = 0; s < 4; ++s) c = MFMA16(qf2[b2][s], kf[nb][s], c);
                        pq[2 * half + b2][nb] = c; }
                asm volatile("" ::: "memory");
            }
#pragma unroll
            for (int dirb = 0; dirb < 2; ++dirb) {
#pragma unroll
                for (int mb = 0; mb < 4; ++mb) {
                    const int rb0 = 16 * mb + 4 * g4;
                    const f32x4 gFr = *(const LAS f32x4*)(sgcF + rb0), gBr = *(const LAS f32x4*)(sgcB + 60 - rb0);
#pragma unroll
                    for (int nb = 0; nb < 4; ++nb) {
                        const int cc = 16 * nb + n; const float gFc = sgcF[cc], gBc = sgcB[63 - cc];
#pragma unroll
                        for (int i = 0; i < 4; ++i) { const int r = rb0 + i;
                            if (dirb == 0) stg[r * 72 + cc] = (unsigned short)f2bf((nb <= mb && r >= cc) ? pq[mb][nb][i] * __expf(fminf(gFr[i] - gFc, 0.f)) : 0.f);
                            else stg[(63 - r) * 72 + (63 - cc)] = (unsigned short)f2bf((nb >= mb && r <= cc) ? pq[mb][nb][i] * __expf(fminf(gBr[3 - i] - gBc, 0.f)) : 0.f); }
                    }
                }
                const int item = dirb ? itemB : itemF;
#pragma unroll
                for (int it = 0; it < 6; ++it) { const int pc = it * 64 + lane, r = pc < 128 ? (pc >> 2) : 32 + ((pc - 128) >> 3), ch = pc < 128 ? (pc & 3) : ((pc - 128) & 7);
                    const v4u v = *(const LAS v4u*)(wl + r * 144 + ch * 16); *(v4u*)(TQ + (size_t)(NITEM + item) * TQ_ITEM + pc * 8) = v; }
                asm volatile("" ::: "memory");
            }
        }
    }
}
DI bf16x8 ld2x8(const LAS unsigned char* p0, const LAS unsigned char* p1) { const v2u lo = *(const LAS v2u*)p0, hi = *(const LAS v2u*)p1; return __builtin_bit_cast(bf16x8, (v4u){lo.x, lo.y, hi.x, hi.y}); }
DI bf16x8 pack16(const f32x16& x, int s) { v4u p; p.x = cvtpk(x[8 * s], x[8 * s + 1]); p.y = cvtpk(x[8 * s + 2], x[8 * s + 3]); p.z = cvtpk(x[8 * s + 4], x[8 * s + 5]); p.w = cvtpk(x[8 * s + 6], x[8 * s + 7]); return __builtin_bit_cast(bf16x8, p); }
DI void st2x8(LAS unsigned char* p, const v4u v) { *(LAS v2u*)p = (v2u){v.x, v.y}; *(LAS v2u*)(p + 8) = (v2u){v.z, v.w}; }
DI void stperm(LAS unsigned char* rowp, int c, const v4u v) { LAS unsigned char* p = rowp + (16 * (c >> 1) + 4 * (c & 1)) * 2; *(LAS v2u*)p = (v2u){v.x, v.y}; *(LAS v2u*)(p + 16) = (v2u){v.z, v.w}; }
#define SBAR() do { asm volatile("s_waitcnt lgkmcnt(0)" ::: "memory"); __builtin_amdgcn_s_barrier(); asm volatile("" ::: "memory"); } while (0)
#define MULS(x, y) ((x) * (y))
template <int VAR> DI void ph_dn_scan2(CArgs& a, LAS unsigned char* lds, int g) {
    const int t = otid(), lane = t & 63, wave = __builtin_amdgcn_readfirstlane(t >> 6), r = lane & 31, h5 = lane >> 5, i16 = lane & 15, q4 = i16 >> 2, p4 = i16 & 3, blk = (lane >> 4) & 1;
    constexpr int KP = 272, TP = 144, OP = 80;
    constexpr int O_K = 0, O_Q = 64 * KP, O_V = 2 * 64 * KP, O_T = 3 * 64 * KP, O_QK = O_T + 64 * TP, O_SC = O_QK + 64 * TP, SETB = O_SC + 768;
    static_assert(2 * SETB + 4 * 64 * OP <= MISC_OFF, "scan LDS map");
    for (int chain = obid(); chain < 192; chain += gridDim.x) {
        const int seq = chain < 64 ? 8 + (chain >> 4) : (chain - 64) >> 4, h = (chain >> 1) & 7, dir = chain & 1;
        const int s0 = seq < 8 ? seq * 4096 : 32768 + (seq - 8) * 8192, L = seq < 8 ? 4096 : 8192, NC = L >> 6;
        if (wave >= 4) {
            const int tl = t & 255;
            const bf16* QN = (const bf16*)(a.ws + WS_QKVN); const bf16* TQ = (const bf16*)(a.ws + ws_h(g)); const float* SC = (const float*)(a.ws + WS_SC);
            v4u rk[4], rq[4], rv[4], rt[2], rqk[2]; float rs = 0.f;
            int poff[4];
#pragma unroll
            for (int u = 0; u < 4; ++u) { const int idx = tl + 256 * u, ip = idx >> 4, ch = idx & 15; poff[u] = (dir ? 63 - ip : ip) * 3072 + ch * 8; }
#define DN_ISSUE(nn) do { const int r0_ = s0 + 64 * (dir ? NC - 1 - (nn) : (nn)); const size_t it_ = (size_t)(((r0_ >> 6) * 8 + h) * 2 + dir); \
            const bf16* qb_ = QN + (size_t)r0_ * 3072 + h * HD; const bf16* tb_ = TQ + it_ * TQ_ITEM; \
            _Pragma("unroll") for (int u = 0; u < 4; ++u) { rq[u] = *(const v4u*)(qb_ + poff[u]); rk[u] = *(const v4u*)(qb_ + 1024 + poff[u]); rv[u] = *(const v4u*)(qb_ + 2048 + poff[u]); } \
            _Pragma("unroll") for (int u = 0; u < 2; ++u) { const int pc = (u == 0 || tl < 128) ? tl + 256 * u : tl;     \
                rt[u] = *(const v4u*)(tb_ + pc * 8); rqk[u] = *(const v4u*)(tb_ + (size_t)NITEM * TQ_ITEM + pc * 8); } \
            if (tl < 192) rs = SC[it_ * 192 + tl]; } while (0)
#define DN_WRITE(set) do { LAS unsigned char* sb_ = lds + (set) * SETB; \
            _Pragma("unroll") for (int u = 0; u < 4; ++u) { const int idx = tl + 256 * u, ip = idx >> 4, ch = idx & 15; \
                stperm(sb_ + O_K + ip * KP, ch, rk[u]); stperm(sb_ + O_Q + ip * KP, ch, rq[u]); *(LAS v4u*)(sb_ + O_V + ip * KP + ch * 16) = rv[u]; } \
            _Pragma("unroll") for (int u = 0; u < 2; ++u) { if (u == 0 || tl < 128) { const int pc = tl + 256 * u, r_ = pc < 128 ? (pc >> 2) : 32 + ((pc - 128) >> 3), ch_ = pc < 128 ? (pc & 3) : ((pc - 128) & 7); \
                stperm(sb_ + O_T + r_ * TP, ch_, rt[u]); stperm(sb_ + O_QK + r_ * TP, ch_, rqk[u]); } } \
            if (tl < 192) ((LAS float*)(sb_ + O_SC))[tl] = rs; } while (0)
            if (VAR != 4) { DN_ISSUE(0); DN_WRITE(0); if (NC > 1) DN_ISSUE(1); }
            SBAR();
            for (int nn = 0; nn < NC; ++nn) {
                if (VAR != 4 && nn + 1 < NC) { DN_WRITE((nn + 1) & 1); if (nn + 2 < NC) DN_ISSUE(nn + 2); }
                SBAR();
            }
#undef DN_ISSUE
#undef DN_WRITE
        } else {
            bf16* O = (bf16*)(a.ws + (VAR ? (dir ? WS_QKVD + 64 * MiB : WS_QKVD) : (dir ? WS_OB : WS_OF)));
            LAS unsigned char* Ow = lds + 2 * SETB + wave * (64 * OP);
            f32x16 S[4];
#pragma unroll
            for (int kb = 0; kb < 4; ++kb)
#pragma unroll
                for (int i = 0; i < 16; ++i) S[kb][i] = 0.f;
            SBAR();
            for (int nn = 0; nn < NC; ++nn) {
                const LAS unsigned char* sb = lds + (nn & 1) * SETB;
                const LAS unsigned char* Kc = sb + O_K; const LAS unsigned char* Qc = sb + O_Q; const LAS unsigned char* Vt = sb + O_V;
                const LAS unsigned char* Tc = sb + O_T; const LAS unsigned char* QKc = sb + O_QK; const LAS float* sc = (const LAS float*)(sb + O_SC);
                if (VAR != 2) {
                const float eglast = sc[63];
#define LDA(base, pitch, row, col16) (*(const LAS bf16x8*)((base) + (row) * (pitch) + ((col16) * 16 + 8 * h5) * 2))
                f32x16 P[2], Qs[2];
#pragma unroll
                for (int mb = 0; mb < 2; ++mb)
#pragma unroll
                    for (int i = 0; i < 16; ++i) { P[mb][i] = 0.f; Qs[mb][i] = 0.f; }
                bf16x8 fa[2][4];
#define LDG(dst, j_) do { dst[0] = LDA(Kc, KP, r, (j_)); dst[1] = LDA(Kc, KP, 32 + r, (j_)); dst[2] = LDA(Qc, KP, r, (j_)); dst[3] = LDA(Qc, KP, 32 + r, (j_)); } while (0)
                LDG(fa[0], 0);
                bf16x8 tf[6];
#pragma unroll
                for (int j = 0; j < 8; ++j) {
                    if (j + 1 < 8) LDG(fa[(j + 1) & 1], j + 1);
                    else { tf[0] = LDA(Tc, TP, r, 0); tf[1] = LDA(Tc, TP, r, 1); tf[2] = LDA(Tc, TP, 32 + r, 0); tf[3] = LDA(Tc, TP, 32 + r, 1); tf[4] = LDA(Tc, TP, 32 + r, 2); tf[5] = LDA(Tc, TP, 32 + r, 3); }
                    __builtin_amdgcn_sched_barrier(0);
                    const bf16x8 Bf = pack16(S[j >> 1], j & 1);
                    if (VAR != 3) { P[0] = MFMA32(fa[j & 1][0], Bf, P[0]); P[1] = MFMA32(fa[j & 1][1], Bf, P[1]); Qs[0] = MFMA32(Bf, fa[j & 1][2], Qs[0]); Qs[1] = MFMA32(Bf, fa[j & 1][3], Qs[1]); }
                    __builtin_amdgcn_sched_barrier(0);
                }
#undef LDG
#pragma unroll
                for (int mb = 0; mb < 2; ++mb)
#pragma unroll
                    for (int gi = 0; gi < 4; ++gi) {
                        const int tb = 32 * mb + 8 * gi + 4 * h5;
                        const s16x4 v4 = __builtin_amdgcn_ds_read_tr16_b64_v4i16((LAS s16x4*)(Vt + (tb + q4) * KP + (32 * wave + 16 * blk + 4 * p4) * 2));
                        const f32x4 egc4 = *(const LAS f32x4*)(sc + tb), bt4 = *(const LAS f32x4*)(sc + 64 + tb);
#pragma unroll
                        for (int ii = 0; ii < 4; ++ii) P[mb][4 * gi + ii] = MULS(bt4[ii], bf2f((unsigned)(unsigned short)v4[ii]) - MULS(egc4[ii], P[mb][4 * gi + ii]));
                    }
                bf16x8 qf6[6];
                qf6[0] = LDA(QKc, TP, r, 0); qf6[1] = LDA(QKc, TP, r, 1); qf6[2] = LDA(QKc, TP, 32 + r, 0); qf6[3] = LDA(QKc, TP, 32 + r, 1); qf6[4] = LDA(QKc, TP, 32 + r, 2); qf6[5] = LDA(QKc, TP, 32 + r, 3);
                __builtin_amdgcn_sched_barrier(0);
                f32x16 Vn[2];
#pragma unroll
                for (int mb = 0; mb < 2; ++mb)
#pragma unroll
                    for (int i = 0; i < 16; ++i) Vn[mb][i] = 0.f;
                { const bf16x8 R00 = pack16(P[0], 0), R01 = pack16(P[0], 1), R10 = pack16(P[1], 0), R11 = pack16(P[1], 1);
                  Vn[0] = MFMA32(tf[0], R00, Vn[0]); Vn[1] = MFMA32(tf[2], R00, Vn[1]); Vn[0] = MFMA32(tf[1], R01, Vn[0]); Vn[1] = MFMA32(tf[3], R01, Vn[1]); Vn[1] = MFMA32(tf[4], R10, Vn[1]); Vn[1] = MFMA32(tf[5], R11, Vn[1]); }
                s16x4 kt[2][8];
#define LDKT(dst, kb) do { _Pragma("unroll") for (int mj = 0; mj < 2; ++mj) _Pragma("unroll") for (int s = 0; s < 2; ++s) { \
                    dst[(mj * 2 + s) * 2] = __builtin_amdgcn_ds_read_tr16_b64_v4i16((LAS s16x4*)(Kc + (32 * mj + 16 * s + 4 * h5 + q4) * KP + (32 * (kb) + 16 * blk + pc4) * 2)); \
                    dst[(mj * 2 + s) * 2 + 1] = __builtin_amdgcn_ds_read_tr16_b64_v4i16((LAS s16x4*)(Kc + (32 * mj + 16 * s + 8 + 4 * h5 + q4) * KP + (32 * (kb) + 16 * blk + pc4) * 2)); } } while (0)
                const int pc4 = (p4 == 1 ? 8 : (p4 == 2 ? 4 : 4 * p4));
                if (VAR != 5) {
                { const bf16x8 V00 = pack16(Vn[0], 0), V01 = pack16(Vn[0], 1), V10 = pack16(Vn[1], 0), V11 = pack16(Vn[1], 1);
#pragma unroll
                  for (int mb = 0; mb < 2; ++mb) {
                    const float eg = sc[32 * mb + r];
                    f32x16 o = Qs[mb] * eg;
                    if (mb == 0) { o = MFMA32(V00, qf6[0], o); o = MFMA32(V01, qf6[1], o); }
                    else { o = MFMA32(V00, qf6[2], o); o = MFMA32(V01, qf6[3], o); o = MFMA32(V10, qf6[4], o); o = MFMA32(V11, qf6[5], o); }
#pragma unroll
                    for (int gi = 0; gi < 4; ++gi) { if (VAR != 8) *(LAS v2u*)(Ow + (32 * mb + r) * OP + (8 * gi + 4 * h5) * 2) = (v2u){cvtpk(o[4 * gi], o[4 * gi + 1]), cvtpk(o[4 * gi + 2], o[4 * gi + 3])}; else asm volatile("" :: "v"(o[4 * gi])); }
                  } }
                }
#pragma unroll
                for (int mb = 0; mb < 2; ++mb)
#pragma unroll
                    for (int gi = 0; gi < 4; ++gi) { const f32x4 ekd4 = *(const LAS f32x4*)(sc + 128 + 32 * mb + 8 * gi + 4 * h5);
#pragma unroll
                        for (int ii = 0; ii < 4; ++ii) Vn[mb][4 * gi + ii] = MULS(Vn[mb][4 * gi + ii], ekd4[ii]); }
                if (VAR != 6) LDKT(kt[0], 0);
                { const bf16x8 W[4] = {pack16(Vn[0], 0), pack16(Vn[0], 1), pack16(Vn[1], 0), pack16(Vn[1], 1)};
#pragma unroll
                  for (int kb = 0; kb < 4; ++kb) {
                    if (VAR != 6 && kb + 1 < 4) LDKT(kt[(kb + 1) & 1], kb + 1);
                    __builtin_amdgcn_sched_barrier(0);
#pragma unroll
                    for (int i = 0; i < 16; ++i) S[kb][i] = MULS(S[kb][i], eglast);
#pragma unroll
                    for (int q = 0; q < 4; ++q) if (VAR != 6) S[kb] = MFMA32(__builtin_shufflevector(kt[kb & 1][2 * q], kt[kb & 1][2 * q + 1], 0, 1, 2, 3, 4, 5, 6, 7), W[q], S[kb]);
                    __builtin_amdgcn_sched_barrier(0);
                  } }
#undef LDA
#undef LDKT
                if (VAR != 5 && VAR != 8) {
                { const int row0 = s0 + 64 * (dir ? NC - 1 - nn : nn);
#pragma unroll
                  for (int it = 0; it < 4; ++it) { const int idx = it * 64 + lane, ip = idx >> 2, ch = idx & 3;
                      const v4u ov_ = *(const LAS v4u*)(Ow + ip * OP + ch * 16); if (VAR != 7) *(v4u*)(O + (size_t)(row0 + (dir ? 63 - ip : ip)) * 1024 + h * HD + 32 * wave + ch * 8) = ov_; else asm volatile("" :: "v"(ov_)); } }
                }
                }
                SBAR();
            }
        }
    }
}
DI void ph_dn_merge(CArgs& a, int l) {
    const int lane = otid() & 63, wave = __builtin_amdgcn_readfirstlane(otid() >> 6), gw = obid() * NWAVES + wave, NGW = gridDim.x * NWAVES;
    const bf16* OF = (const bf16*)(a.ws + WS_OF); const bf16* OB = (const bf16*)(a.ws + WS_OB); const bf16* Z = (const bf16*)(a.ws + WS_Z); bf16* MIX = (bf16*)(a.ws + WS_MIX);
    const float* gain = a.in[9] + (size_t)l * HD + (lane & 7) * 16;
    float gn[16];
#pragma unroll
    for (int i = 0; i < 16; ++i) gn[i] = gain[i];
    for (int r = gw; r < TG; r += NGW) {
        float o[16], z[16]; float ss = 0.f;
#pragma unroll
        for (int hf = 0; hf < 2; ++hf) {
            const v4u f = *(const v4u*)(OF + (size_t)r * 1024 + lane * 16 + hf * 8), b = *(const v4u*)(OB + (size_t)r * 1024 + lane * 16 + hf * 8), zz = *(const v4u*)(Z + (size_t)r * 1024 + lane * 16 + hf * 8);
            const unsigned fw[4] = {f.x, f.y, f.z, f.w}, bw[4] = {b.x, b.y, b.z, b.w}, zw[4] = {zz.x, zz.y, zz.z, zz.w};
#pragma unroll
            for (int k = 0; k < 4; ++k) { o[hf * 8 + 2 * k] = bflo(fw[k]) + bflo(bw[k]); o[hf * 8 + 2 * k + 1] = bfhi(fw[k]) + bfhi(bw[k]); z[hf * 8 + 2 * k] = bflo(zw[k]); z[hf * 8 + 2 * k + 1] = bfhi(zw[k]); }
        }
#pragma unroll
        for (int i = 0; i < 16; ++i) ss += o[i] * o[i];
        ss += shx(ss, 1); ss += shx(ss, 2); ss += shx(ss, 4);
        const float rinv = rsqrtf(ss * (1.f / HD) + EPS);
        unsigned w[8];
#pragma unroll
        for (int k = 0; k < 8; ++k) w[k] = pk2(o[2 * k] * rinv * gn[2 * k] * siluf(z[2 * k]), o[2 * k + 1] * rinv * gn[2 * k + 1] * siluf(z[2 * k + 1]));
        *(v4u*)(MIX + (size_t)r * DM + 1024 + lane * 16) = (v4u){w[0], w[1], w[2], w[3]};
        *(v4u*)(MIX + (size_t)r * DM + 1024 + lane * 16 + 8) = (v4u){w[4], w[5], w[6], w[7]};
    }
}
DI void ph_ffn_fix(CArgs& a, int l) {
    const bf16* ED = (const bf16*)(a.ws + WS_EDGE); bf16* GA = (bf16*)(a.ws + WS_GACT);
    const float* cw = a.in[14] + (size_t)l * 3 * NUP; const float* cb = a.in[15] + (size_t)l * NUP;
    constexpr int NCG = DFF / 8, NBLK = TG / 64;
    for (int task = obid() * NTHR + otid(); task < NBLK * NCG * 2; task += gridDim.x * NTHR) {
        const int which = task & 1, t2 = task >> 1, blk = t2 / NCG, c0 = (t2 % NCG) * 8, row0 = blk * 64;
        int s0, L; seq_of(row0, s0, L);
        const v4u zz = (v4u){0u, 0u, 0u, 0u};
        const bf16* e = ED + (size_t)blk * 4 * NUP + c0;
        v4u pg, pu, cg, cu, ng, nu; int row;
        if (which == 0) { row = row0; const bool hp = row0 > s0;
            pg = hp ? *(const v4u*)(e - NUP) : zz; pu = hp ? *(const v4u*)(e - NUP + DFF) : zz;
            cg = *(const v4u*)e; cu = *(const v4u*)(e + DFF); ng = *(const v4u*)(e + NUP); nu = *(const v4u*)(e + NUP + DFF); }
        else { row = row0 + 63; const bool hn = row0 + 64 < s0 + L;
            pg = *(const v4u*)(e + 2 * NUP); pu = *(const v4u*)(e + 2 * NUP + DFF); cg = *(const v4u*)(e + 3 * NUP); cu = *(const v4u*)(e + 3 * NUP + DFF);
            ng = hn ? *(const v4u*)(e + 4 * NUP) : zz; nu = hn ? *(const v4u*)(e + 4 * NUP + DFF) : zz; }
        const unsigned a0[4] = {pg.x, pg.y, pg.z, pg.w}, a1[4] = {cg.x, cg.y, cg.z, cg.w}, a2[4] = {ng.x, ng.y, ng.z, ng.w};
        const unsigned b0[4] = {pu.x, pu.y, pu.z, pu.w}, b1[4] = {cu.x, cu.y, cu.z, cu.w}, b2[4] = {nu.x, nu.y, nu.z, nu.w};
        unsigned w[4];
#pragma unroll
        for (int k = 0; k < 4; ++k) {
            const int c = c0 + 2 * k;
            const float g0 = cw[c] * bflo(a0[k]) + cw[NUP + c] * bflo(a1[k]) + cw[2 * NUP + c] * bflo(a2[k]) + cb[c];
            const float g1 = cw[c + 1] * bfhi(a0[k]) + cw[NUP + c + 1] * bfhi(a1[k]) + cw[2 * NUP + c + 1] * bfhi(a2[k]) + cb[c + 1];
            const float u0 = cw[DFF + c] * bflo(b0[k]) + cw[NUP + DFF + c] * bflo(b1[k]) + cw[2 * NUP + DFF + c] * bflo(b2[k]) + cb[DFF + c];
            const float u1 = cw[DFF + c + 1] * bfhi(b0[k]) + cw[NUP + DFF + c + 1] * bfhi(b1[k]) + cw[2 * NUP + DFF + c + 1] * bfhi(b2[k]) + cb[DFF + c + 1];
            w[k] = cvtpk(siluf(g0) * u0, siluf(g1) * u1);
        }
        *(v4u*)(GA + (size_t)row * DFF + c0) = (v4u){w[0], w[1], w[2], w[3]};
    }
}
#ifndef SCANVAR
#define SCANVAR 0
#endif
#ifndef WGM_IN
#define WGM_IN 4
#endif
#ifndef WGM_OUT
#define WGM_OUT 4
#endif
#ifndef WGM_UP
#define WGM_UP 4
#endif
#ifndef WGM_DN
#define WGM_DN 4
#endif
#ifndef PROBE
#define PROBE 0
#endif
#ifndef ATTVAR
#define ATTVAR 0
#endif
constexpr int NSTEPS = 1 + DEPTH * (1 + NGRP * (7 + 3 + 1)) + NGRP + ((PROBE & 64) ? DEPTH * NGRP : 0);
__global__ void __launch_bounds__(NTHR, 2) fwd(Args a_unused) {
    extern __shared__ __attribute__((aligned(16))) unsigned char lds_raw[];
    LAS unsigned char* lds = (LAS unsigned char*)lds_raw;
    const int tid = threadIdx.x;
    CArgs* ap0 = (CArgs*)__builtin_amdgcn_kernarg_segment_ptr();
#define a (*({ CArgs* p_ = ap0; asm volatile("" : "+s"(p_)); p_; }))
    volatile LAS unsigned* MISC = (volatile LAS unsigned*)(lds + MISC_OFF);
    for (int u = tid; u < (LDS_BYTES - MISC_OFF) / 4; u += NTHR) ((LAS unsigned*)(lds + MISC_OFF))[u] = 0u;
    __syncthreads();
    unsigned* ctl = (unsigned*)(a.ws + WS_CTL);
    const bool single = (a.s_hi - a.s_lo) > 1;
    XcdBarrier bar; bar.bar = ctl + CW_BAR; bar.x = 0; bar.st = nullptr;
    if (single) bar = xcd_barrier_post(ctl + CW_BAR, MISC + 8);
    int step = 0, L0 = 0, G0 = 0, HF0 = 0;
#define REP(bit) for (int rep_ = 0; rep_ < (((PROBE) >> (bit)) & 1) + 1; ++rep_)
#define RUN(...) do { if (step >= a.s_lo && step < a.s_hi) { int l = L0, g = G0, half = HF0; asm volatile("" : "+s"(l), "+s"(g), "+s"(half)); (void)l; (void)g; (void)half; __builtin_amdgcn_s_waitcnt(0);   __VA_ARGS__; if (step + 1 < a.s_hi) { XcdBarrier b2_ = bar; asm volatile("" : "+s"(b2_.bar), "+s"(b2_.x)); xcd_barrier(b2_); } } ++step; } while (0)
    RUN(ph_bias(a.in[2], (float*)(a.ws + WS_BIAS)));
    for (L0 = 0; L0 < DEPTH; ++L0) {
        RUN(REP(5) ph_weights(a, l, lds));
        for (G0 = 0; G0 < NGRP; ++G0) {
            if (L0 == 0) RUN(REP(4) ph_prenorm(a, l, g));
            RUN(REP(0) { pg8::Gemm gm{(const bf16*)(a.ws + ws_h(g)), (const bf16*)(a.ws + WS_WIN), TG, INP, DM}; pg8::StaticOrder S; S.init(TG, INP, (int)gridDim.x, (int)blockIdx.x, WGM_IN);
                  pg8::EpiRoute E{(bf16*)(a.ws + WS_QKVA), (bf16*)(a.ws + WS_QKVD), (bf16*)(a.ws + WS_Z), (float*)(a.ws + WS_GATES), 3072, 3072, 1024, 12, 24, 28};
                  pg8::gemm_phase<pg8::EpiRoute, pg8::StaticOrder, true, true>(lds, gm, S, E); });
            RUN(REP(1) ph_dn_prep(a, l));
            RUN(REP(2) ph_dn_stageA(a, lds, g));
            RUN(REP(3) { if (rep_ == 0) ph_dn_scan2<0>(a, lds, g); else if (SCANVAR >= 0) ph_dn_scan2<(SCANVAR >= 0 ? SCANVAR : 0)>(a, lds, g); ph_attn2<0>(a, lds, l, g, rep_); });
#if (PROBE & 64)
            RUN(ph_attn2<ATTVAR>(a, lds, l, g, 1));
#endif
            RUN(REP(4) { ph_attn_merge(a, l); ph_dn_merge(a, l); });
            RUN(REP(0) { pg8::Gemm gm{(const bf16*)(a.ws + WS_MIX), (const bf16*)(a.ws + WS_WOUT), TG, DM, DM}; pg8::StaticOrder S; S.init(TG, DM, (int)gridDim.x, (int)blockIdx.x, WGM_OUT);
                  pg8::EpiRoute E{(bf16*)(a.ws + WS_MIXED), nullptr, nullptr, nullptr, DM, 0, 0, 1 << 20, 1 << 20, 1 << 20};
                  pg8::gemm_phase<pg8::EpiRoute, pg8::StaticOrder, true, true>(lds, gm, S, E); });
            RUN({ ph_postmix<0>(a, l, g); if (PROBE & 256) ph_postmix<1>(a, l, g); });
            RUN(REP(0) { pg8::Gemm gm{(const bf16*)(a.ws + ws_h(g)), (const bf16*)(a.ws + WS_WUP), TG, NUP, DM}; pg8::StaticOrder S; S.init(TG, NUP, (int)gridDim.x, (int)blockIdx.x, WGM_UP);
                  pg8::EpiGate E{(bf16*)(a.ws + WS_GACT), (bf16*)(a.ws + WS_EDGE), a.in[14] + (size_t)l * 3 * NUP, a.in[15] + (size_t)l * NUP};
                  pg8::gemm_phase<pg8::EpiGate, pg8::StaticOrder, true, true>(lds, gm, S, E); });
            RUN(REP(7) ph_ffn_fix(a, l));
            RUN(REP(0) { pg8::Gemm gm{(const bf16*)(a.ws + WS_GACT), (const bf16*)(a.ws + WS_WDN), TG, DM, DFF}; pg8::StaticOrder S; S.init(TG, DM, (int)gridDim.x, (int)blockIdx.x, WGM_DN);
                  pg8::EpiRoute E{(bf16*)(a.ws + WS_F), nullptr, nullptr, nullptr, DM, 0, 0, 1 << 20, 1 << 20, 1 << 20};
                  pg8::gemm_phase<pg8::EpiRoute, pg8::StaticOrder, true, true>(lds, gm, S, E); });
            RUN({ ph_postffn<0>(a, l, g); if (PROBE & 512) ph_postffn<1>(a, l, g); });
        }
    }
#undef RUN
#undef a
}

#ifndef ONE_LAUNCH
#define ONE_LAUNCH 1
#endif
extern "C" void kernel_launch(void* const* d_in, const int* in_sizes, int n_in, void* d_out, int out_size, void* d_ws, size_t ws_size, hipStream_t stream) {
    static int grid = 0;
    if (grid == 0) {
        if (n_in != 18 || ws_size < WS_END || out_size != 2 * 32768 * DM) { fprintf(stderr, "kernel_launch: unexpected shapes (n_in %d, out %d, ws %zu; need ws >= %zu)\n", n_in, out_size, ws_size, (size_t)WS_END); grid = -1; return; }
        int dev = 0, cus = 0;
        if (hipGetDevice(&dev) != hipSuccess || hipDeviceGetAttribute(&cus, hipDeviceAttributeMultiprocessorCount, dev) != hipSuccess) { grid = -1; return; }
        if (hipFuncSetAttribute((const void*)fwd, hipFuncAttributeMaxDynamicSharedMemorySize, LDS_BYTES) != hipSuccess) { fprintf(stderr, "kernel_launch: hipFuncSetAttribute failed\n"); grid = -1; return; }
        int per_cu = 0;
        if (hipOccupancyMaxActiveBlocksPerMultiprocessor(&per_cu, (const void*)fwd, NTHR, LDS_BYTES) != hipSuccess || per_cu < 1) { fprintf(stderr, "kernel_launch: occupancy query says %d\n", per_cu); }
        (void)hipGetLastError();
        grid = cus;
    }
    if (grid < 0) return;
    (void)hipMemsetAsync((char*)d_ws + WS_CTL, 0, CTL_ZERO_BYTES, stream);
    Args a{};
    for (int i = 0; i < 18; ++i) a.in[i] = (const float*)d_in[i];
    a.out = (float*)d_out; a.ws = (unsigned char*)d_ws;
    if (ONE_LAUNCH) { a.s_lo = 0; a.s_hi = NSTEPS; hipLaunchKernelGGL(fwd, dim3(grid), dim3(NTHR), LDS_BYTES, stream, a); }
    else for (int s = 0; s < NSTEPS; ++s) { a.s_lo = s; a.s_hi = s + 1; hipLaunchKernelGGL(fwd, dim3(grid), dim3(NTHR), LDS_BYTES, stream, a); }
}
```

Before: 28.92 ms.

## Fuse post-mix and post-FFN residual RMSNorms into out/down projection GEMM epilogues

New measurement: 28.49 ms. Within noise of the previous version (-1.5%).

```diff
diff --git a/kernel.hip b/kernel.hip
--- a/kernel.hip
+++ b/kernel.hip
@@ -107,6 +107,129 @@
                 }
             }
         }
+    }
+};
+
+__device__ __forceinline__ float xch_sum4(float x) {
+    float a = x, b = x;
+    asm volatile("s_nop 1\n\tv_permlane16_swap_b32 %0, %1\n\ts_nop 1" : "+v"(a), "+v"(b));
+    x = a + b; a = x; b = x;
+    asm volatile("s_nop 1\n\tv_permlane32_swap_b32 %0, %1\n\ts_nop 1" : "+v"(a), "+v"(b));
+    return a + b; }
+struct EpiPM {
+    static constexpr bool PERM = true, AFTER_DRAIN = false;
+    const unsigned long long __attribute__((address_space(4)))* ka;
+    int gi1, gi2, goff1, goff2;
+    unsigned h_off, xch_off, cnt_off;
+    PG8_LAS float* sc;
+    int npan, last;
+    unsigned dbg_mixed, dbg_x, dbg_h;
+    __device__ __forceinline__ void exchange(int which, const float (&p)[2][4], float (&r)[2][4], const Unit& u, int t, int wr, int wc, int fr, int fq) const {
+#pragma unroll
+        for (int ai = 0; ai < 2; ++ai)
+#pragma unroll
+            for (int m = 0; m < 4; ++m) { const float v = xch_sum4(p[ai][m]); if (fq == 0) sc[wc * 256 + ai * HALF + wr * 64 + m * 16 + fr] = v; }
+        asm volatile("s_waitcnt lgkmcnt(0)" ::: "memory"); __builtin_amdgcn_s_barrier(); asm volatile("" ::: "memory");
+        unsigned char* ws_ = (unsigned char*)ka[19];
+        typedef __attribute__((address_space(1))) unsigned gu32;
+        gu32* sl = (gu32*)(unsigned*)(ws_ + xch_off) + ((size_t)which * npan + u.pm) * 2048;
+        if (t < 256) { const float part = (sc[t] + sc[256 + t]) + (sc[512 + t] + sc[768 + t]);
+            __hip_atomic_store(sl + u.pn * 256 + t, __builtin_bit_cast(unsigned, part), __ATOMIC_RELAXED, __HIP_MEMORY_SCOPE_AGENT); }
+        asm volatile("s_waitcnt vmcnt(0) lgkmcnt(0)" ::: "memory"); __builtin_amdgcn_s_barrier(); asm volatile("" ::: "memory");
+        if (t == 0) { gu32* c = (gu32*)(unsigned*)(ws_ + cnt_off) + which * npan + u.pm; __hip_atomic_fetch_add(c, 1u, __ATOMIC_RELAXED, __HIP_MEMORY_SCOPE_AGENT);
+            while (__hip_atomic_load(c, __ATOMIC_RELAXED, __HIP_MEMORY_SCOPE_AGENT) < 8u) __builtin_amdgcn_s_sleep(1);
+            __builtin_amdgcn_fence(__ATOMIC_ACQUIRE, "agent"); }
+        asm volatile("s_waitcnt vmcnt(0) lgkmcnt(0)" ::: "memory"); __builtin_amdgcn_s_barrier(); asm volatile("" ::: "memory");
+        if (t < 256) { float tot = 0.f;
+#pragma unroll
+            for (int q = 0; q < 8; ++q) tot += __builtin_bit_cast(float, __hip_atomic_load(sl + q * 256 + t, __ATOMIC_RELAXED, __HIP_MEMORY_SCOPE_AGENT));
+            const float rs_ = __builtin_amdgcn_rsqf(tot * (1.f / 2048.f) + 1e-6f); sc[1024 + t] = rs_;
+            if (dbg_mixed && u.pn == 0) ((float*)(ws_ + xch_off + (4u << 20)))[(size_t)which * 65536 + u.pm * 256 + t] = rs_; }
+        asm volatile("s_waitcnt vmcnt(0) lgkmcnt(0)" ::: "memory"); __builtin_amdgcn_s_barrier(); asm volatile("" ::: "memory");
+#pragma unroll
+        for (int ai = 0; ai < 2; ++ai)
+#pragma unroll
+            for (int m = 0; m < 4; ++m) r[ai][m] = sc[1024 + ai * HALF + wr * 64 + m * 16 + fr];
+        asm volatile("s_waitcnt lgkmcnt(0)" ::: "memory"); __builtin_amdgcn_s_barrier(); asm volatile("" ::: "memory");
+    }
+    __device__ __forceinline__ void operator()(const f32x4 (&acc_)[2][2][4][2], const Unit& u, int wr, int wc, int fr_, int fq_) const {
+        f32x4 (&acc)[2][2][4][2] = const_cast<f32x4 (&)[2][2][4][2]>(acc_);
+        (void)fr_; (void)fq_;
+#define EPM_LANE() int lane_ = (int)__builtin_amdgcn_mbcnt_hi(~0u, __builtin_amdgcn_mbcnt_lo(~0u, 0u)); asm volatile("" : "+v"(lane_)); const int fr = lane_ & 15, fq = lane_ >> 4; \
+        const int t = (wr * 4 + wc) * 64 + fq * 16 + fr; const int col0 = u.pn * BM + wc * 32 + 8 * fq; (void)t; (void)col0
+        float* xrow = (float*)ka[18];
+        float p[2][4], rinv[2][4];
+        if (dbg_mixed) { EPM_LANE(); bf16_t* MX = (bf16_t*)((unsigned char*)ka[19] + dbg_mixed);
+#pragma unroll
+            for (int ai = 0; ai < 2; ++ai)
+#pragma unroll
+                for (int m = 0; m < 4; ++m) { const size_t R = (size_t)u.pm * BM + ai * HALF + wr * 64 + m * 16 + fr;
+#pragma unroll
+                    for (int bj = 0; bj < 2; ++bj) { const f32x4 v0 = acc[ai][bj][m][0], v1 = acc[ai][bj][m][1];
+                        u32x4 w; w.x = cvt_pk_bf16(v0[0], v0[1]); w.y = cvt_pk_bf16(v0[2], v0[3]); w.z = cvt_pk_bf16(v1[0], v1[1]); w.w = cvt_pk_bf16(v1[2], v1[3]);
+                        *(u32x4*)(MX + R * 2048 + col0 + bj * HALF) = w; } } }
+        { EPM_LANE();
+#pragma unroll
+        for (int ai = 0; ai < 2; ++ai)
+#pragma unroll
+            for (int m = 0; m < 4; ++m) { float s = 0.f;
+#pragma unroll
+                for (int bj = 0; bj < 2; ++bj)
+#pragma unroll
+                    for (int n = 0; n < 2; ++n) { const f32x4 v = acc[ai][bj][m][n]; s += (v[0] * v[0] + v[1] * v[1]) + (v[2] * v[2] + v[3] * v[3]); }
+                p[ai][m] = s; }
+        exchange(0, p, rinv, u, t, wr, wc, fr, fq); }
+        { EPM_LANE(); f32x4 G[2][2];
+          const float* g1 = (const float*)ka[gi1] + goff1;
+#pragma unroll
+          for (int bj = 0; bj < 2; ++bj) { G[bj][0] = *(const f32x4*)(g1 + col0 + bj * HALF); G[bj][1] = *(const f32x4*)(g1 + col0 + bj * HALF + 4); }
+#pragma unroll
+          for (int ai = 0; ai < 2; ++ai) {
+            u32x4 xw4[4][2];
+#pragma unroll
+            for (int m = 0; m < 4; ++m) { const size_t R = (size_t)u.pm * BM + ai * HALF + wr * 64 + m * 16 + fr; const bf16_t* xr = (const bf16_t*)(xrow + R * 2048);
+#pragma unroll
+                for (int bj = 0; bj < 2; ++bj) xw4[m][bj] = *(const u32x4*)(xr + col0 + bj * HALF); }
+#pragma unroll
+            for (int m = 0; m < 4; ++m) {
+                float s = 0.f; const float ri = rinv[ai][m];
+#pragma unroll
+                for (int bj = 0; bj < 2; ++bj) { const unsigned w[4] = {xw4[m][bj].x, xw4[m][bj].y, xw4[m][bj].z, xw4[m][bj].w};
+#pragma unroll
+                    for (int n = 0; n < 2; ++n) { f32x4 v = acc[ai][bj][m][n]; const f32x4 gg = G[bj][n];
+                        v[0] = __builtin_bit_cast(float, w[2 * n] << 16) + v[0] * ri * gg[0]; v[1] = __builtin_bit_cast(float, w[2 * n] & 0xffff0000u) + v[1] * ri * gg[1];
+                        v[2] = __builtin_bit_cast(float, w[2 * n + 1] << 16) + v[2] * ri * gg[2]; v[3] = __builtin_bit_cast(float, w[2 * n + 1] & 0xffff0000u) + v[3] * ri * gg[3];
+                        acc[ai][bj][m][n] = v; s += (v[0] * v[0] + v[1] * v[1]) + (v[2] * v[2] + v[3] * v[3]); } }
+                p[ai][m] = s; }
+            asm volatile("" ::: "memory"); }
+        exchange(1, p, rinv, u, t, wr, wc, fr, fq); }
+        EPM_LANE();
+        if (last) {
+#pragma unroll
+            for (int ai = 0; ai < 2; ++ai)
+#pragma unroll
+                for (int m = 0; m < 4; ++m) { const size_t R = (size_t)u.pm * BM + ai * HALF + wr * 64 + m * 16 + fr; float* xo = xrow + R * 2048 + col0;
+#pragma unroll
+                    for (int bj = 0; bj < 2; ++bj) { *(f32x4*)(xo + bj * HALF) = acc[ai][bj][m][0]; *(f32x4*)(xo + bj * HALF + 4) = acc[ai][bj][m][1]; } }
+        } else {
+            f32x4 G[2][2]; const float* g2 = (const float*)ka[gi2] + goff2;
+#pragma unroll
+            for (int bj = 0; bj < 2; ++bj) { G[bj][0] = *(const f32x4*)(g2 + col0 + bj * HALF); G[bj][1] = *(const f32x4*)(g2 + col0 + bj * HALF + 4); }
+            bf16_t* H = (bf16_t*)((unsigned char*)ka[19] + h_off);
+#pragma unroll
+            for (int ai = 0; ai < 2; ++ai)
+#pragma unroll
+                for (int m = 0; m < 4; ++m) { const size_t R = (size_t)u.pm * BM + ai * HALF + wr * 64 + m * 16 + fr; bf16_t* xo = dbg_x ? (bf16_t*)((unsigned char*)ka[19] + dbg_x) + R * 2048 + col0 : (bf16_t*)(xrow + R * 2048) + col0; bf16_t* ho = (dbg_h ? (bf16_t*)((unsigned char*)ka[19] + dbg_h) : H) + R * 2048 + col0;
+                    const float s2 = rinv[ai][m];
+#pragma unroll
+                    for (int bj = 0; bj < 2; ++bj) { const f32x4 v0 = acc[ai][bj][m][0], v1 = acc[ai][bj][m][1]; const f32x4 a0 = G[bj][0], a1 = G[bj][1];
+                        u32x4 w; w.x = cvt_pk_bf16(v0[0], v0[1]); w.y = cvt_pk_bf16(v0[2], v0[3]); w.z = cvt_pk_bf16(v1[0], v1[1]); w.w = cvt_pk_bf16(v1[2], v1[3]);
+                        *(u32x4*)(xo + bj * HALF) = w;
+                        w.x = cvt_pk_bf16(v0[0] * s2 * a0[0], v0[1] * s2 * a0[1]); w.y = cvt_pk_bf16(v0[2] * s2 * a0[2], v0[3] * s2 * a0[3]);
+                        w.z = cvt_pk_bf16(v1[0] * s2 * a1[0], v1[1] * s2 * a1[1]); w.w = cvt_pk_bf16(v1[2] * s2 * a1[2], v1[3] * s2 * a1[3]);
+                        *(u32x4*)(ho + bj * HALF) = w; } }
+        }
+#undef EPM_LANE
     }
 };
 template <class Epi, class Sched, bool ALIGN_EPI = false, bool SP2 = false>
@@ -303,7 +426,8 @@
 #define EPS (oc(1e-6f))
 constexpr int NWAVES = 8, NTHR = 512;
 constexpr size_t MiB = 1u << 20;
-constexpr size_t WS_CTL = 0, CTL_ZERO_BYTES = 64 * 1024;
+constexpr size_t WS_CTL = 0, CTL_ZERO_BYTES = 128 * 1024;
+constexpr int CW_XCH = 16384;
 constexpr size_t WS_BIAS = 512 * 1024;
 constexpr size_t WS_WIN = 1 * MiB, WS_WOUT = 30 * MiB, WS_WUP = 38 * MiB, WS_WDN = 82 * MiB;
 constexpr size_t WS_H = 104 * MiB;
@@ -323,7 +447,8 @@
 constexpr size_t WS_F = 1272 * MiB;
 __host__ __device__ __forceinline__ constexpr size_t ws_h(int) { return WS_H; }
 constexpr size_t WS_SC = 1924 * MiB;
-constexpr size_t WS_END = 1936 * MiB;
+constexpr size_t WS_XCH = 1936 * MiB;
+constexpr size_t WS_END = 1941 * MiB;
 constexpr int CW_BAR = 1024;
 constexpr int CW_ATTQ = 8192;
 constexpr int RING_BYTES = 131072, LDS_BYTES = 163840, MISC_OFF = LDS_BYTES - 512;
@@ -343,16 +468,10 @@
 DI void dma16s(const void* sbase, unsigned voff, LAS void* l) {
     asm volatile("s_mov_b32 m0, %2\n\ts_nop 0\n\tglobal_load_lds_dwordx4 %0, %1" :: "v"(voff), "s"(sbase), "s"((unsigned)(size_t)l) : "memory", "m0"); }
 template <int N> DI float row_ror(float x) { return __builtin_bit_cast(float, __builtin_amdgcn_mov_dpp(__builtin_bit_cast(int, x), 0x120 + N, 0xf, 0xf, true)); }
-DI float xr_max(float x) {
-    auto s = __builtin_amdgcn_permlane16_swap(__builtin_bit_cast(unsigned, x), __builtin_bit_cast(unsigned, x), false, false);
-    x = fmaxf(__builtin_bit_cast(float, s[0]), __builtin_bit_cast(float, s[1]));
-    auto t = __builtin_amdgcn_permlane32_swap(__builtin_bit_cast(unsigned, x), __builtin_bit_cast(unsigned, x), false, false);
-    return fmaxf(__builtin_bit_cast(float, t[0]), __builtin_bit_cast(float, t[1])); }
-DI float xr_sum(float x) {
-    auto s = __builtin_amdgcn_permlane16_swap(__builtin_bit_cast(unsigned, x), __builtin_bit_cast(unsigned, x), false, false);
-    x = __builtin_bit_cast(float, s[0]) + __builtin_bit_cast(float, s[1]);
-    auto t = __builtin_amdgcn_permlane32_swap(__builtin_bit_cast(unsigned, x), __builtin_bit_cast(unsigned, x), false, false);
-    return __builtin_bit_cast(float, t[0]) + __builtin_bit_cast(float, t[1]); }
+DI void plswap16(float& a, float& b) { asm volatile("s_nop 1\n\tv_permlane16_swap_b32 %0, %1\n\ts_nop 1" : "+v"(a), "+v"(b)); }
+DI void plswap32(float& a, float& b) { asm volatile("s_nop 1\n\tv_permlane32_swap_b32 %0, %1\n\ts_nop 1" : "+v"(a), "+v"(b)); }
+DI float xr_max(float x) { float a = x, b = x; plswap16(a, b); x = fmaxf(a, b); a = x; b = x; plswap32(a, b); return fmaxf(a, b); }
+DI float xr_sum(float x) { float a = x, b = x; plswap16(a, b); x = a + b; a = x; b = x; plswap32(a, b); return a + b; }
 DI float bf2f(unsigned v) { return __uint_as_float(v << 16); }
 DI float bflo(unsigned w) { return __uint_as_float(w << 16); }
 DI float bfhi(unsigned w) { return __uint_as_float(w & 0xffff0000u); }
@@ -446,22 +565,25 @@
         f32x4 va[8], vb[8]; load_xrow(a, l, grow(g, r), lane, va); load_xrow(a, l, grow(g, r1), lane, vb);
         st_row_bf16(H + (size_t)r * DM, lane, va, rsqrtf(wave_sum(sumsq8(va)) * (1.f / DM) + EPS), gain);
         st_row_bf16(H + (size_t)r1 * DM, lane, vb, rsqrtf(wave_sum(sumsq8(vb)) * (1.f / DM) + EPS), gain);
+        { v2u* xa_ = (v2u*)(a.out + grow(g, r) * DM); v2u* xb_ = (v2u*)(a.out + grow(g, r1) * DM);
+#pragma unroll
+          for (int j = 0; j < 8; ++j) { v2u w; w.x = cvtpk(va[j].x, va[j].y); w.y = cvtpk(va[j].z, va[j].w); xa_[lane + 64 * j] = w; w.x = cvtpk(vb[j].x, vb[j].y); w.y = cvtpk(vb[j].z, vb[j].w); xb_[lane + 64 * j] = w; } }
     }
 }
 template <int PV> DI void postmix_row(CArgs& a, int g, int r, size_t R, int lane, const v2u (&mw)[8], f32x4 (&x)[8], const f32x4* g1, const f32x4* g2) {
     f32x4 v[8]; cvt_row(mw, v);
-    const float rinv = rsqrtf(wave_sum(sumsq8(v)) * (1.f / DM) + EPS);
-    v2u* xo = PV ? (v2u*)((bf16*)(a.ws + WS_QKVN) + R * DM) : (v2u*)(a.out + R * DM);
+    const float rinv = PV == 3 ? ((const float*)(a.ws + WS_XCH + 4 * MiB))[r] : rsqrtf(wave_sum(sumsq8(v)) * (1.f / DM) + EPS);
+    v2u* xo = PV == 1 ? (v2u*)((bf16*)(a.ws + WS_QKVN) + R * DM) : (v2u*)(a.out + R * DM);
 #pragma unroll
     for (int j = 0; j < 8; ++j) { const f32x4 gg = g1[lane + 64 * j]; x[j] = x[j] + v[j] * rinv * gg; v2u w; w.x = cvtpk(x[j].x, x[j].y); w.y = cvtpk(x[j].z, x[j].w); xo[lane + 64 * j] = w; }
-    st_row_bf16((bf16*)(a.ws + (PV ? WS_QKVD : ws_h(g))) + (size_t)r * DM, lane, x, rsqrtf(wave_sum(sumsq8(x)) * (1.f / DM) + EPS), g2);
+    st_row_bf16((bf16*)(a.ws + ((PV == 1 || PV == 2) ? WS_QKVD : ws_h(g))) + (size_t)r * DM, lane, x, PV == 3 ? ((const float*)(a.ws + WS_XCH + 4 * MiB))[TG + r] : rsqrtf(wave_sum(sumsq8(x)) * (1.f / DM) + EPS), g2);
 }
 template <int PV> DI void ph_postmix(CArgs& a, int l, int g) {
     const int lane = otid() & 63, wave = __builtin_amdgcn_readfirstlane(otid() >> 6), gw = obid() * NWAVES + wave, NGW = gridDim.x * NWAVES;
     const f32x4* g1 = (const f32x4*)(a.in[11] + (size_t)l * DM); const f32x4* g2 = (const f32x4*)(a.in[12] + (size_t)l * DM);
     const bf16* MX = (const bf16*)(a.ws + WS_MIXED);
-    for (int rr = gw; rr < TG; rr += 2 * NGW) {
-        const int r = TG - 1 - rr, r1 = r - NGW; const size_t R = grow(g, r), R1 = grow(g, r1);
+    for (int r = gw; r < TG; r += 2 * NGW) {
+        const int r1 = r + NGW; const size_t R = grow(g, r), R1 = grow(g, r1);
         v2u ma[8], mb[8]; f32x4 xa[8], xb[8];
         ld_row_bf16(MX + (size_t)r * DM, lane, ma); load_xrow(a, l, R, lane, xa); ld_row_bf16(MX + (size_t)r1 * DM, lane, mb); load_xrow(a, l, R1, lane, xb);
         postmix_row<PV>(a, g, r, R, lane, ma, xa, g1, g2); postmix_row<PV>(a, g, r1, R1, lane, mb, xb, g1, g2);
@@ -483,12 +605,11 @@
 template <int PV> DI void ph_postffn(CArgs& a, int l, int g) {
     const int lane = otid() & 63, wave = __builtin_amdgcn_readfirstlane(otid() >> 6), gw = obid() * NWAVES + wave, NGW = gridDim.x * NWAVES;
     const f32x4* g1 = (const f32x4*)(a.in[17] + (size_t)l * DM); const bf16* FB = (const bf16*)(a.ws + WS_F);
-    for (int rr = gw; rr < TG; rr += 4 * NGW) {
-        const int r = TG - 1 - rr, r1 = r - NGW, r2 = r - 2 * NGW, r3 = r - 3 * NGW; const size_t R = grow(g, r), R1 = grow(g, r1), R2 = grow(g, r2), R3 = grow(g, r3);
-        v2u fa[8], fb[8], fc[8], fd[8], xa[8], xb[8], xc[8], xd[8];
+    for (int r = gw; r < TG; r += 2 * NGW) {
+        const int r1 = r + NGW; const size_t R = grow(g, r), R1 = grow(g, r1);
+        v2u fa[8], fb[8], xa[8], xb[8];
         ld_row_bf16(FB + (size_t)r * DM, lane, fa); ld_row_bf16((const bf16*)(a.out + R * DM), lane, xa); ld_row_bf16(FB + (size_t)r1 * DM, lane, fb); ld_row_bf16((const bf16*)(a.out + R1 * DM), lane, xb);
-        ld_row_bf16(FB + (size_t)r2 * DM, lane, fc); ld_row_bf16((const bf16*)(a.out + R2 * DM), lane, xc); ld_row_bf16(FB + (size_t)r3 * DM, lane, fd); ld_row_bf16((const bf16*)(a.out + R3 * DM), lane, xd);
-        postffn_row<PV>(a, l, g, r, R, lane, fa, xa, g1); postffn_row<PV>(a, l, g, r1, R1, lane, fb, xb, g1); postffn_row<PV>(a, l, g, r2, R2, lane, fc, xc, g1); postffn_row<PV>(a, l, g, r3, R3, lane, fd, xd, g1);
+        postffn_row<PV>(a, l, g, r, R, lane, fa, xa, g1); postffn_row<PV>(a, l, g, r1, R1, lane, fb, xb, g1);
     }
 }
 DI void ph_attn_simple(CArgs& a, int l) {
@@ -830,7 +951,7 @@
     const float* cw = a.in[5] + (size_t)l * 3 * 3072;
     constexpr int RS = 32, NSTRIP = TG / RS;
     for (int task = gw; task < NSTRIP * 6; task += NGW) {
-        const int strip = NSTRIP - 1 - task / 6, cgp = task % 6, c0 = cgp * 512 + lane * 8, which = c0 >> 10, r0 = strip * RS;
+        const int strip = task / 6, cgp = task % 6, c0 = cgp * 512 + lane * 8, which = c0 >> 10, r0 = strip * RS;
         int s0, L; seq_of(r0, s0, L);
         float w0[8], w1[8], w2[8];
 #pragma unroll
@@ -1082,7 +1203,7 @@
         const int seq = chain < 64 ? 8 + (chain >> 4) : (chain - 64) >> 4, h = (chain >> 1) & 7, dir = chain & 1;
         const int s0 = seq < 8 ? seq * 4096 : 32768 + (seq - 8) * 8192, L = seq < 8 ? 4096 : 8192, NC = L >> 6;
         if (wave >= 4) {
-            const int tl = t & 255;
+            int tL_ = t; asm volatile("" : "+v"(tL_)); const int tl = tL_ & 255;
             const bf16* QN = (const bf16*)(a.ws + WS_QKVN); const bf16* TQ = (const bf16*)(a.ws + ws_h(g)); const float* SC = (const float*)(a.ws + WS_SC);
             v4u rk[4], rq[4], rv[4], rt[2], rqk[2]; float rs = 0.f;
             int poff[4];
@@ -1109,6 +1230,8 @@
 #undef DN_ISSUE
 #undef DN_WRITE
         } else {
+            int tc_ = t; asm volatile("" : "+v"(tc_));
+            const int lane = tc_ & 63, r = lane & 31, h5 = lane >> 5, i16 = lane & 15, q4 = i16 >> 2, p4 = i16 & 3, blk = (lane >> 4) & 1;
             bf16* O = (bf16*)(a.ws + (VAR ? (dir ? WS_QKVD + 64 * MiB : WS_QKVD) : (dir ? WS_OB : WS_OF)));
             LAS unsigned char* Ow = lds + 2 * SETB + wave * (64 * OP);
             f32x16 S[4];
@@ -1291,7 +1414,13 @@
 #ifndef ATTVAR
 #define ATTVAR 0
 #endif
-constexpr int NSTEPS = 1 + DEPTH * (1 + NGRP * (7 + 3 + 1)) + NGRP + ((PROBE & 64) ? DEPTH * NGRP : 0);
+#ifndef DBG_X
+#define DBG_X WS_QKVD
+#endif
+#ifndef DBG_H
+#define DBG_H WS_OF
+#endif
+constexpr int NSTEPS = 1 + DEPTH * (1 + NGRP * 9) + NGRP + ((PROBE & 64) ? DEPTH * NGRP : 0);
 __global__ void __launch_bounds__(NTHR, 2) fwd(Args a_unused) {
     extern __shared__ __attribute__((aligned(16))) unsigned char lds_raw[];
     LAS unsigned char* lds = (LAS unsigned char*)lds_raw;
@@ -1324,17 +1453,17 @@
 #endif
             RUN(REP(4) { ph_attn_merge(a, l); ph_dn_merge(a, l); });
             RUN(REP(0) { pg8::Gemm gm{(const bf16*)(a.ws + WS_MIX), (const bf16*)(a.ws + WS_WOUT), TG, DM, DM}; pg8::StaticOrder S; S.init(TG, DM, (int)gridDim.x, (int)blockIdx.x, WGM_OUT);
-                  pg8::EpiRoute E{(bf16*)(a.ws + WS_MIXED), nullptr, nullptr, nullptr, DM, 0, 0, 1 << 20, 1 << 20, 1 << 20};
-                  pg8::gemm_phase<pg8::EpiRoute, pg8::StaticOrder, true, true>(lds, gm, S, E); });
-            RUN({ ph_postmix<0>(a, l, g); if (PROBE & 256) ph_postmix<1>(a, l, g); });
+                  pg8::EpiPM E{(const unsigned long long __attribute__((address_space(4)))*)&a, 11, 12, l * DM, l * DM, (unsigned)WS_H, (unsigned)WS_XCH, (unsigned)(WS_CTL + 4 * (CW_XCH + (l * 2 + 0) * 512)),
+                                (LAS float*)(lds + RING_BYTES), TG / 256, 0, 0u, 0u, 0u};
+                  pg8::gemm_phase<pg8::EpiPM, pg8::StaticOrder, true, true>(lds, gm, S, E); });
             RUN(REP(0) { pg8::Gemm gm{(const bf16*)(a.ws + ws_h(g)), (const bf16*)(a.ws + WS_WUP), TG, NUP, DM}; pg8::StaticOrder S; S.init(TG, NUP, (int)gridDim.x, (int)blockIdx.x, WGM_UP);
                   pg8::EpiGate E{(bf16*)(a.ws + WS_GACT), (bf16*)(a.ws + WS_EDGE), a.in[14] + (size_t)l * 3 * NUP, a.in[15] + (size_t)l * NUP};
                   pg8::gemm_phase<pg8::EpiGate, pg8::StaticOrder, true, true>(lds, gm, S, E); });
             RUN(REP(7) ph_ffn_fix(a, l));
             RUN(REP(0) { pg8::Gemm gm{(const bf16*)(a.ws + WS_GACT), (const bf16*)(a.ws + WS_WDN), TG, DM, DFF}; pg8::StaticOrder S; S.init(TG, DM, (int)gridDim.x, (int)blockIdx.x, WGM_DN);
-                  pg8::EpiRoute E{(bf16*)(a.ws + WS_F), nullptr, nullptr, nullptr, DM, 0, 0, 1 << 20, 1 << 20, 1 << 20};
-                  pg8::gemm_phase<pg8::EpiRoute, pg8::StaticOrder, true, true>(lds, gm, S, E); });
-            RUN({ ph_postffn<0>(a, l, g); if (PROBE & 512) ph_postffn<1>(a, l, g); });
+                  pg8::EpiPM E{(const unsigned long long __attribute__((address_space(4)))*)&a, 17, 3, l * DM, (l + 1 < DEPTH ? l + 1 : l) * DM, (unsigned)WS_H, (unsigned)WS_XCH, (unsigned)(WS_CTL + 4 * (CW_XCH + (l * 2 + 1) * 512)),
+                                (LAS float*)(lds + RING_BYTES), TG / 256, l == DEPTH - 1, 0u, 0u, 0u};
+                  pg8::gemm_phase<pg8::EpiPM, pg8::StaticOrder, true, true>(lds, gm, S, E); });
         }
     }
 #undef RUN
```
